# Optimization experiments

Hardware: AMD Instinct MI355X
Metric: run time of the kernel (lower is better)

Reference implementation:

```python
"""One inference step of a 2-layer hybrid causal decoder trunk built from parallel gated branches.

Each layer applies sandwich RMSNorm around every sub-layer:
  x += 0.5 * post1(SwiGLU_1(pre1(x)))                       (macaron half-step FFN)
  h  = pre_m(x); z = h @ w_in    single combined projection whose columns are partitioned into
       attention q/k/v | short-conv B, C, xin | gMLP u, v | conformer GLU pair | 4 branch gates
  A: dilated sliding-window attention, head groups (window, dilation) = (128,1), (512,4), (2048,16),
     4 heads of dim 64 each, ALiBi distance penalty; outputs of the same head slot in the three
     groups are merged with weights proportional to their softmax denominators -> w_out_a
  B: short gated conv      w_out_b( Bg * dwconv3( Cg * xin ) )
  C: chunked gMLP gating   w_out_c( u * (W_s LN(v) + b) ), chunks of 128 positions,
     lower-triangular 128x128 W_s per head group (4 groups of 128 channels)
  D: conformer conv module GLU -> causal depthwise conv (width 31) -> LayerNorm -> swish -> w_out_d
  x += post_m( w_o( sum_i sigmoid(gate_i) * branch_i ) )
  x += 0.5 * post2(SwiGLU_2(pre2(x)))

Inputs:
  x_prompt (BATCH, SEQ, D_MODEL)            positions 0..SEQ-1
  x_sample (DEC_BATCH, DEC_SEQ, D_MODEL)    positions PAST_LEN..PAST_LEN+DEC_SEQ-1
  cache_attn_w128 / w512 / w2048 (DEPTH, DEC_BATCH, min(W, PAST_LEN), 2, 4, 64)
        K (index 0) and V (index 1) rows of positions PAST_LEN-min(W,PAST_LEN)..PAST_LEN-1
  state_conv_b (DEPTH, DEC_BATCH, 2, 512)   last 2 rows of Cg*xin
  state_conv_d (DEPTH, DEC_BATCH, 30, 512)  last 30 GLU output rows
  weights, each stacked over a leading DEPTH axis.
Returns the tuple:
  y_prompt (BATCH, SEQ, D_MODEL), y_sample (DEC_BATCH, DEC_SEQ, D_MODEL),
  new_attn_w128_prompt, new_attn_w512_prompt, new_attn_w2048_prompt : (DEPTH, BATCH, min(W, SEQ), 2, 4, 64)
  new_attn_w128_sample, new_attn_w512_sample, new_attn_w2048_sample : (DEPTH, DEC_BATCH, DEC_SEQ, 2, 4, 64)
  new_conv_b_prompt (DEPTH, BATCH, 2, 512), new_conv_b_sample (DEPTH, DEC_BATCH, 2, 512),
  new_gmlp_v_sample (DEPTH, DEC_BATCH, DEC_SEQ, 512)   normalised v rows of the newly opened chunk,
  new_conv_d_prompt (DEPTH, BATCH, 30, 512), new_conv_d_sample (DEPTH, DEC_BATCH, 30, 512)
"""
import jax, jax.numpy as jnp
from jax import lax
import numpy as np

D_MODEL = 1024
BATCH = 4
SEQ = 4096
DEPTH = 2
DEC_BATCH = 128
DEC_SEQ = 8
PAST_LEN = 2048

HEAD_DIM = 64
A_GROUPS = ((128, 1), (512, 4), (2048, 16))
A_HPG = 4
A_HEADS = A_HPG * len(A_GROUPS)
A_WIDTH = A_HEADS * HEAD_DIM
A_OUT = A_HPG * HEAD_DIM
B_WIDTH = D_MODEL // 2
B_CONV = 3
C_WIDTH = D_MODEL // 2
C_CHUNK = 128
C_GROUPS = 4
C_GDIM = C_WIDTH // C_GROUPS
D_WIDTH = D_MODEL // 2
D_CONV = 31
D_FF = 2816
N_BRANCH = 4
IN_SPLITS = (A_WIDTH, A_WIDTH, A_WIDTH, B_WIDTH, B_WIDTH, B_WIDTH, C_WIDTH, C_WIDTH, 2 * D_WIDTH, N_BRANCH * D_MODEL)
IN_COLS = sum(IN_SPLITS)
EPS = 1e-6


def _rmsnorm(x, g):
    xf = x.astype(jnp.float32)
    y = xf * lax.rsqrt(jnp.mean(xf * xf, axis=-1, keepdims=True) + EPS)
    return (y * g.astype(jnp.float32)).astype(x.dtype)


def _layernorm(x, g, b):
    xf = x.astype(jnp.float32)
    mu = jnp.mean(xf, axis=-1, keepdims=True)
    xc = xf - mu
    var = jnp.mean(xc * xc, axis=-1, keepdims=True)
    return (xc * lax.rsqrt(var + EPS) * g.astype(jnp.float32) + b.astype(jnp.float32)).astype(x.dtype)


def _swiglu(x, wg, wu, wd):
    return (jax.nn.silu(x @ wg) * (x @ wu)) @ wd


def _half_ffn(x, pre_g, post_g, wg, wu, wd):
    return x + 0.5 * _rmsnorm(_swiglu(_rmsnorm(x, pre_g), wg, wu, wd), post_g)


def _alibi_slopes():
    return jnp.exp2(-8.0 * jnp.arange(1, A_HEADS + 1, dtype=jnp.float32) / A_HEADS)


def _dwconv(xpad, w):
    c = xpad.shape[-1]
    return lax.conv_general_dilated(xpad, w[:, None, :], window_strides=(1,), padding='VALID',
                                    dimension_numbers=('NWC', 'WIO', 'NWC'), feature_group_count=c)


def _softmax_with_lse(s):
    m = jnp.max(s, axis=-1, keepdims=True)
    p = jnp.exp(s - m)
    den = jnp.sum(p, axis=-1, keepdims=True)
    return p / den, (m + jnp.log(den))[..., 0]


def _dilated_prompt(q, k, v, window, dil, slopes):
    n, s_len, h, dh = q.shape
    nk = window // dil
    ln = s_len // dil
    nblk = -(-ln // nk)
    lp = nblk * nk

    def to_blocks(t):
        t = t.reshape(n, ln, dil, h, dh).transpose(0, 2, 1, 3, 4)
        t = jnp.pad(t, ((0, 0), (0, 0), (0, lp - ln), (0, 0), (0, 0)))
        return t.reshape(n, dil, nblk, nk, h, dh)

    def with_prev(t):
        prev = jnp.pad(t, ((0, 0), (0, 0), (1, 0), (0, 0), (0, 0), (0, 0)))[:, :, :-1]
        return jnp.concatenate([prev, t], axis=3)

    qb = to_blocks(q)
    kk = with_prev(to_blocks(k))
    vv = with_prev(to_blocks(v))
    s = jnp.einsum('brnqhd,brnkhd->brnhqk', qb, kk).astype(jnp.float32) * (dh ** -0.5)
    rel = nk + jnp.arange(nk)[:, None] - jnp.arange(2 * nk)[None, :]
    kidx = jnp.arange(nblk)[:, None] * nk - nk + jnp.arange(2 * nk)[None, :]
    valid = ((rel >= 0) & (rel <= nk))[None] & (kidx >= 0)[:, None, :]
    bias = -slopes[:, None, None] * (dil * rel).astype(jnp.float32)
    s = jnp.where(valid[:, None], s + bias, -jnp.inf)
    p, lse = _softmax_with_lse(s)
    o = jnp.einsum('brnhqk,brnkhd->brnqhd', p, vv.astype(jnp.float32))
    o = o.reshape(n, dil, lp, h, dh)[:, :, :ln].transpose(0, 2, 1, 3, 4).reshape(n, s_len, h, dh)
    lse = lse.transpose(0, 1, 2, 4, 3).reshape(n, dil, lp, h)[:, :, :ln].transpose(0, 2, 1, 3).reshape(n, s_len, h)
    return o, lse


def _dilated_sample(q, k_new, v_new, k_buf, v_buf, window, dil, slopes):
    n, t_len, h, dh = q.shape
    nk = window // dil
    lw = k_buf.shape[1]
    kk = jnp.concatenate([k_buf, k_new], axis=1)
    vv = jnp.concatenate([v_buf, v_new], axis=1)
    steps = jnp.arange(nk + 1)
    idx = lw + jnp.arange(t_len)[:, None] - dil * steps[None, :]
    valid = idx >= 0
    idx = jnp.maximum(idx, 0)
    kg = kk[:, idx]
    vg = vv[:, idx]
    s = jnp.einsum('bthd,btkhd->bhtk', q, kg).astype(jnp.float32) * (dh ** -0.5)
    bias = -slopes[:, None, None] * (dil * steps).astype(jnp.float32)[None, None, :]
    s = jnp.where(valid[None, None], s + bias, -jnp.inf)
    p, lse = _softmax_with_lse(s)
    o = jnp.einsum('bhtk,btkhd->bthd', p, vg.astype(jnp.float32))
    return o, lse.transpose(0, 2, 1)


def _mixer(h, W, l, st, prompt):
    n, t_len, _ = h.shape
    cuts = [int(c) for c in np.cumsum(IN_SPLITS)[:-1]]
    z = h @ W['w_in'][l]
    q, k, v, b_gate, c_gate, b_in, u, gv, glu_in, gates = jnp.split(z, cuts, axis=-1)

    q = q.reshape(n, t_len, A_HEADS, HEAD_DIM)
    k = k.reshape(n, t_len, A_HEADS, HEAD_DIM)
    v = v.reshape(n, t_len, A_HEADS, HEAD_DIM)
    slopes = _alibi_slopes()
    outs, lses, new_attn = [], [], []
    for g, (win, dil) in enumerate(A_GROUPS):
        hs = slice(g * A_HPG, (g + 1) * A_HPG)
        qg, kg, vg = q[:, :, hs], k[:, :, hs], v[:, :, hs]
        if prompt:
            o, lse = _dilated_prompt(qg, kg, vg, win, dil, slopes[hs])
            keep = min(win, t_len)
            new_attn.append(jnp.stack([kg[:, t_len - keep:], vg[:, t_len - keep:]], axis=2))
        else:
            buf = st[0][g]
            o, lse = _dilated_sample(qg, kg, vg, buf[:, :, 0], buf[:, :, 1], win, dil, slopes[hs])
            new_attn.append(jnp.stack([kg, vg], axis=2))
        outs.append(o)
        lses.append(lse)
    wts = jax.nn.softmax(jnp.stack(lses, axis=0), axis=0)
    attn = jnp.sum(wts[..., None] * jnp.stack(outs, axis=0), axis=0)
    br_a = attn.reshape(n, t_len, A_OUT).astype(h.dtype) @ W['w_out_a'][l]

    zc = c_gate * b_in
    prev_b = jnp.zeros((n, B_CONV - 1, B_WIDTH), h.dtype) if prompt else st[1]
    zpad = jnp.concatenate([prev_b, zc], axis=1)
    br_b = (b_gate * _dwconv(zpad, W['conv_b_w'][l])) @ W['w_out_b'][l]
    new_b = zpad[:, -(B_CONV - 1):]

    vn = _layernorm(gv, W['gmlp_ln_g'][l], W['gmlp_ln_b'][l])
    ws = jnp.where(jnp.tril(jnp.ones((C_CHUNK, C_CHUNK), dtype=bool)), W['gmlp_ws'][l], 0)
    if prompt:
        vr = vn.reshape(n, t_len // C_CHUNK, C_CHUNK, C_GROUPS, C_GDIM)
        mixed = jnp.einsum('gts,bnsgc->bntgc', ws, vr) + W['gmlp_b'][l].T[None, None, :, :, None]
    else:
        vr = vn.reshape(n, t_len, C_GROUPS, C_GDIM)
        mixed = jnp.einsum('gts,bsgc->btgc', ws[:, :t_len, :t_len], vr) + W['gmlp_b'][l][:, :t_len].T[None, :, :, None]
    br_c = (u * mixed.reshape(n, t_len, C_WIDTH)) @ W['w_out_c'][l]

    a_half, g_half = jnp.split(glu_in, 2, axis=-1)
    glu = a_half * jax.nn.sigmoid(g_half)
    prev_d = jnp.zeros((n, D_CONV - 1, D_WIDTH), h.dtype) if prompt else st[2]
    gpad = jnp.concatenate([prev_d, glu], axis=1)
    dc = _dwconv(gpad, W['conv_d_w'][l]) + W['conv_d_b'][l]
    br_d = jax.nn.silu(_layernorm(dc, W['conv_d_ln_g'][l], W['conv_d_ln_b'][l])) @ W['w_out_d'][l]
    new_d = gpad[:, -(D_CONV - 1):]

    gs = jax.nn.sigmoid(gates).reshape(n, t_len, N_BRANCH, D_MODEL)
    merged = gs[:, :, 0] * br_a + gs[:, :, 1] * br_b + gs[:, :, 2] * br_c + gs[:, :, 3] * br_d
    y = merged @ W['w_o'][l]
    return y, new_attn, new_b, vn, new_d


def _layer(x, W, l, st, prompt):
    x = _half_ffn(x, W['ffn1_pre_g'][l], W['ffn1_post_g'][l], W['ffn1_w_gate'][l], W['ffn1_w_up'][l], W['ffn1_w_down'][l])
    y, new_attn, new_b, vn, new_d = _mixer(_rmsnorm(x, W['mix_pre_g'][l]), W, l, st, prompt)
    x = x + _rmsnorm(y, W['mix_post_g'][l])
    x = _half_ffn(x, W['ffn2_pre_g'][l], W['ffn2_post_g'][l], W['ffn2_w_gate'][l], W['ffn2_w_up'][l], W['ffn2_w_down'][l])
    return x, new_attn, new_b, vn, new_d


def setup_inputs(seed: int = 0) -> dict:
    key = jax.random.key(seed)
    keys = list(jax.random.split(key, 64))

    def nrm(shape, scale):
        return jax.random.normal(keys.pop(), shape, jnp.float32) * scale

    def gain(width):
        return 1.0 + nrm((DEPTH, width), 0.02)

    inp = {}
    inp['x_prompt'] = nrm((BATCH, SEQ, D_MODEL), 1.0)
    inp['x_sample'] = nrm((DEC_BATCH, DEC_SEQ, D_MODEL), 1.0)
    for win, _ in A_GROUPS:
        inp['cache_attn_w' + str(win)] = nrm((DEPTH, DEC_BATCH, min(win, PAST_LEN), 2, A_HPG, HEAD_DIM), 1.0)
    inp['state_conv_b'] = nrm((DEPTH, DEC_BATCH, B_CONV - 1, B_WIDTH), 1.0)
    inp['state_conv_d'] = nrm((DEPTH, DEC_BATCH, D_CONV - 1, D_WIDTH), 0.5)
    inp['ffn1_pre_g'] = gain(D_MODEL)
    inp['ffn1_post_g'] = gain(D_MODEL)
    inp['ffn1_w_gate'] = nrm((DEPTH, D_MODEL, D_FF), D_MODEL ** -0.5)
    inp['ffn1_w_up'] = nrm((DEPTH, D_MODEL, D_FF), D_MODEL ** -0.5)
    inp['ffn1_w_down'] = nrm((DEPTH, D_FF, D_MODEL), D_FF ** -0.5)
    inp['mix_pre_g'] = gain(D_MODEL)
    inp['mix_post_g'] = gain(D_MODEL)
    inp['w_in'] = nrm((DEPTH, D_MODEL, IN_COLS), D_MODEL ** -0.5)
    inp['w_out_a'] = nrm((DEPTH, A_OUT, D_MODEL), A_OUT ** -0.5)
    inp['conv_b_w'] = nrm((DEPTH, B_CONV, B_WIDTH), B_CONV ** -0.5)
    inp['w_out_b'] = nrm((DEPTH, B_WIDTH, D_MODEL), B_WIDTH ** -0.5)
    inp['gmlp_ln_g'] = gain(C_WIDTH)
    inp['gmlp_ln_b'] = nrm((DEPTH, C_WIDTH), 0.02)
    inp['gmlp_ws'] = nrm((DEPTH, C_GROUPS, C_CHUNK, C_CHUNK), C_CHUNK ** -0.5)
    inp['gmlp_b'] = 1.0 + nrm((DEPTH, C_GROUPS, C_CHUNK), 0.05)
    inp['w_out_c'] = nrm((DEPTH, C_WIDTH, D_MODEL), C_WIDTH ** -0.5)
    inp['conv_d_w'] = nrm((DEPTH, D_CONV, D_WIDTH), D_CONV ** -0.5)
    inp['conv_d_b'] = nrm((DEPTH, D_WIDTH), 0.02)
    inp['conv_d_ln_g'] = gain(D_WIDTH)
    inp['conv_d_ln_b'] = nrm((DEPTH, D_WIDTH), 0.02)
    inp['w_out_d'] = nrm((DEPTH, D_WIDTH, D_MODEL), D_WIDTH ** -0.5)
    inp['w_o'] = nrm((DEPTH, D_MODEL, D_MODEL), D_MODEL ** -0.5)
    inp['ffn2_pre_g'] = gain(D_MODEL)
    inp['ffn2_post_g'] = gain(D_MODEL)
    inp['ffn2_w_gate'] = nrm((DEPTH, D_MODEL, D_FF), D_MODEL ** -0.5)
    inp['ffn2_w_up'] = nrm((DEPTH, D_MODEL, D_FF), D_MODEL ** -0.5)
    inp['ffn2_w_down'] = nrm((DEPTH, D_FF, D_MODEL), D_FF ** -0.5)
    return inp


def reference(x_prompt, x_sample, cache_attn_w128, cache_attn_w512, cache_attn_w2048, state_conv_b, state_conv_d,
              ffn1_pre_g, ffn1_post_g, ffn1_w_gate, ffn1_w_up, ffn1_w_down, mix_pre_g, mix_post_g, w_in,
              w_out_a, conv_b_w, w_out_b, gmlp_ln_g, gmlp_ln_b, gmlp_ws, gmlp_b, w_out_c, conv_d_w, conv_d_b,
              conv_d_ln_g, conv_d_ln_b, w_out_d, w_o, ffn2_pre_g, ffn2_post_g, ffn2_w_gate, ffn2_w_up, ffn2_w_down):
    W = dict(ffn1_pre_g=ffn1_pre_g, ffn1_post_g=ffn1_post_g, ffn1_w_gate=ffn1_w_gate, ffn1_w_up=ffn1_w_up,
             ffn1_w_down=ffn1_w_down, mix_pre_g=mix_pre_g, mix_post_g=mix_post_g, w_in=w_in, w_out_a=w_out_a,
             conv_b_w=conv_b_w, w_out_b=w_out_b, gmlp_ln_g=gmlp_ln_g, gmlp_ln_b=gmlp_ln_b, gmlp_ws=gmlp_ws,
             gmlp_b=gmlp_b, w_out_c=w_out_c, conv_d_w=conv_d_w, conv_d_b=conv_d_b, conv_d_ln_g=conv_d_ln_g,
             conv_d_ln_b=conv_d_ln_b, w_out_d=w_out_d, w_o=w_o, ffn2_pre_g=ffn2_pre_g, ffn2_post_g=ffn2_post_g,
             ffn2_w_gate=ffn2_w_gate, ffn2_w_up=ffn2_w_up, ffn2_w_down=ffn2_w_down)
    attn_caches = (cache_attn_w128, cache_attn_w512, cache_attn_w2048)
    yp, ys = x_prompt, x_sample
    pa = [[] for _ in A_GROUPS]
    sa = [[] for _ in A_GROUPS]
    pb, sb, sc, pd, sd = [], [], [], [], []
    for l in range(DEPTH):
        yp, na, nb, _, nd = _layer(yp, W, l, None, True)
        for g in range(len(A_GROUPS)):
            pa[g].append(na[g])
        pb.append(nb)
        pd.append(nd)
        st = ([c[l] for c in attn_caches], state_conv_b[l], state_conv_d[l])
        ys, na, nb, vn, nd = _layer(ys, W, l, st, False)
        for g in range(len(A_GROUPS)):
            sa[g].append(na[g])
        sb.append(nb)
        sc.append(vn)
        sd.append(nd)
    new_attn_w128_prompt = jnp.stack(pa[0], axis=0)
    new_attn_w512_prompt = jnp.stack(pa[1], axis=0)
    new_attn_w2048_prompt = jnp.stack(pa[2], axis=0)
    new_attn_w128_sample = jnp.stack(sa[0], axis=0)
    new_attn_w512_sample = jnp.stack(sa[1], axis=0)
    new_attn_w2048_sample = jnp.stack(sa[2], axis=0)
    new_conv_b_prompt = jnp.stack(pb, axis=0)
    new_conv_b_sample = jnp.stack(sb, axis=0)
    new_gmlp_v_sample = jnp.stack(sc, axis=0)
    new_conv_d_prompt = jnp.stack(pd, axis=0)
    new_conv_d_sample = jnp.stack(sd, axis=0)
    return (yp, ys, new_attn_w128_prompt, new_attn_w512_prompt, new_attn_w2048_prompt,
            new_attn_w128_sample, new_attn_w512_sample, new_attn_w2048_sample,
            new_conv_b_prompt, new_conv_b_sample, new_gmlp_v_sample, new_conv_d_prompt, new_conv_d_sample)
```

## Files before the change

### kernel.hip

```cpp
#include <hip/hip_runtime.h>
#include <cstdio>
#include <cstdint>

#ifndef MK_N_LAUNCHES
#define MK_N_LAUNCHES 1
#endif

#define GAS __attribute__((address_space(1)))
#define LAS __attribute__((address_space(3)))
typedef unsigned short bf16;
typedef unsigned v4u __attribute__((ext_vector_type(4)));
typedef unsigned v2u __attribute__((ext_vector_type(2)));
typedef float f32x4 __attribute__((ext_vector_type(4)));
typedef float f32x2 __attribute__((ext_vector_type(2)));
typedef short bf16x8 __attribute__((ext_vector_type(8)));
typedef short s16x4 __attribute__((ext_vector_type(4)));
typedef GAS unsigned gu32;

constexpr int TP = 16384, TS = 1024, T = TP + TS, DM = 1024, FF = 2816, ZP = 9984, BRP = 1792, SEQ = 4096, NSEQ = 128, DSEQ = 8;
constexpr int ZQ = 0, ZK = 768, ZV = 1536, ZBG = 2304, ZCG = 2816, ZBI = 3328, ZU = 3840, ZGV = 4352, ZGA = 4864, ZGG = 5376, ZGT = 5888;
constexpr int BR_A = 0, BR_B = 256, BR_C = 768, BR_D = 1280;
constexpr float EPS = 1e-6f, LOG2E = 1.4426950408889634f, LN2 = 0.6931471805599453f;
constexpr size_t O_YP = 0, O_YS = 16777216, O_A128P = 17825792, O_A512P = 18350080, O_A2048P = 20447232, O_A128S = 28835840, O_A512S = 29884416,
                 O_A2048S = 30932992, O_CBP = 31981568, O_CBS = 31989760, O_GVS = 32251904, O_CDP = 33300480, O_CDS = 33423360, O_END = 37355520;
enum { I_XP = 0, I_XS, I_C128, I_C512, I_C2048, I_SB, I_SD, I_F1PRE, I_F1POST, I_F1G, I_F1U, I_F1D, I_MPRE, I_MPOST, I_WIN, I_WOA, I_CBW, I_WOB, I_GLG, I_GLB,
       I_GWS, I_GB, I_WOC, I_CDW, I_CDB, I_CDLG, I_CDLB, I_WOD, I_WO, I_F2PRE, I_F2POST, I_F2G, I_F2U, I_F2D, N_IN };
constexpr size_t MiB = 1u << 20;
constexpr size_t WS_CTL = 0, CTL_ZERO_BYTES = 1 * MiB;
constexpr size_t WS_W = 2 * MiB, W_LSTRIDE = 64 * MiB, W_GU1 = 0, W_D1 = 12 * MiB, W_IN = 18 * MiB, W_OUT = 38 * MiB, W_O = 42 * MiB, W_GU2 = 44 * MiB, W_D2 = 56 * MiB;
constexpr size_t WS_XN = 130 * MiB, WS_ACT = 164 * MiB, WS_F = 258 * MiB, WS_Z = 326 * MiB, WS_OP = 658 * MiB, WS_LSE = 682 * MiB, WS_BR = 683 * MiB,
                 WS_MG32 = 743 * MiB, WS_MG = 811 * MiB, WS_END = 845 * MiB;
constexpr int CW_TMO = 0, CW_BAR = 4096;
constexpr int LDS_BYTES = 147456, MISC_OFF = LDS_BYTES - 256;
constexpr int NWAVES = 8, NTHR = 512;
constexpr int NPHASE = 25;

#define LDS_WAIT() asm volatile("s_waitcnt lgkmcnt(0)" ::: "memory")
#define VM_WAIT() asm volatile("s_waitcnt vmcnt(0)" ::: "memory")
#define RLX_AGENT __ATOMIC_RELAXED, __HIP_MEMORY_SCOPE_AGENT
__device__ __forceinline__ unsigned cvt_pk_bf16(float lo, float hi) { unsigned r; asm volatile("v_cvt_pk_bf16_f32 %0, %1, %2" : "=v"(r) : "v"(lo), "v"(hi)); return r; }
__device__ __forceinline__ float bf_lo(unsigned w) { return __uint_as_float(w << 16); }
__device__ __forceinline__ float bf_hi(unsigned w) { return __uint_as_float(w & 0xffff0000u); }
__device__ __forceinline__ float bf1(bf16 h) { return __uint_as_float((unsigned)h << 16); }
__device__ __forceinline__ float fexp2(float x) { return __builtin_amdgcn_exp2f(x); }
__device__ __forceinline__ float frcp(float x) { return __builtin_amdgcn_rcpf(x); }
__device__ __forceinline__ float sigmoidf_(float x) { return frcp(1.0f + fexp2(-LOG2E * x)); }
__device__ __forceinline__ float wave_sum(float v) {
#pragma unroll
    for (int o = 1; o < 64; o <<= 1) v += __shfl_xor(v, o);
    return v;
}
__device__ __forceinline__ void unpack8(const v4u w, float (&f)[8]) {
    f[0] = bf_lo(w.x); f[1] = bf_hi(w.x); f[2] = bf_lo(w.y); f[3] = bf_hi(w.y); f[4] = bf_lo(w.z); f[5] = bf_hi(w.z); f[6] = bf_lo(w.w); f[7] = bf_hi(w.w);
}
__device__ __forceinline__ v4u pack8(const float (&f)[8]) { v4u w; w.x = cvt_pk_bf16(f[0], f[1]); w.y = cvt_pk_bf16(f[2], f[3]); w.z = cvt_pk_bf16(f[4], f[5]); w.w = cvt_pk_bf16(f[6], f[7]); return w; }

namespace pg8 {
typedef unsigned short bf16_t;
typedef unsigned u32x4 __attribute__((ext_vector_type(4)));
constexpr int BM = 256, BK = 64, HALF = 128, HTB = HALF * BK * 2, STAGE_BYTES = 8 * HTB, NXCD = 8, WGM = 8;
__host__ __device__ __forceinline__ int lds_byte(int r, int c) { const int st = (r >> 4) * 2 + (c >> 5), rr = r & 15, cc = c & 31, ob = rr * 64 + cc * 2; return st * 1024 + (ob ^ (((ob >> 9) & 1) << 5)); }
__host__ __device__ __forceinline__ void stage_rc(int b, int& R, int& C) { const int st = b / 1024, sb = b % 1024, swz = sb ^ (((sb >> 9) & 1) << 5); R = (st >> 1) * 16 + swz / 64; C = (st & 1) * 32 + (swz % 64) / 2; }
__host__ __device__ __forceinline__ int perm32(int rho) { const int n = rho >> 4, i = rho & 15; return 8 * (i >> 2) + 4 * n + (i & 3); }
struct Unit { int pm, pn; };
template <int K_, int LDA_, int LDB_> struct Gemm { const bf16_t* A; const bf16_t* Bt; static constexpr int K = K_, lda = LDA_, ldb = LDB_; };
template <int M_, int N_> struct StaticOrder {
    static constexpr int nM = M_ / BM, nN = N_ / BM, nwg = nM * nN; int G, c;
    __host__ __device__ void init(int G_, int c_) { G = G_; c = c_; }
    __host__ __device__ bool next(int i, Unit& u) const {
        const long L = (long)i * G + c; if (L >= nwg) return false;
        int wgid = (int)L; { const int q = nwg / NXCD, r = nwg % NXCD, xcd = wgid % NXCD, off = wgid / NXCD; wgid = (xcd < r ? xcd * (q + 1) : r * (q + 1) + (xcd - r) * q) + off; }
        const int nig = WGM * nN, gid = wgid / nig, fm = gid * WGM, gsz = (nM - fm) < WGM ? (nM - fm) : WGM;
        u.pm = fm + ((wgid % nig) % gsz); u.pn = (wgid % nig) / gsz; return true;
    }
};
struct EpiSwiGLU {
    static constexpr bool PERM = true;
    bf16_t* O; int ldc;
    __device__ __forceinline__ void operator()(const f32x4 (&acc)[2][2][4][2], const Unit& u, int wr, int wc, int fr, int fq) const {
        const int row0 = u.pm * BM + wr * 64 + fr, col0 = u.pn * HALF + wc * 32 + 8 * fq;
#pragma unroll
        for (int ai = 0; ai < 2; ++ai)
#pragma unroll
            for (int m = 0; m < 4; ++m) {
                float o[8];
#pragma unroll
                for (int n = 0; n < 2; ++n)
#pragma unroll
                    for (int e = 0; e < 4; ++e) { const float g = acc[ai][0][m][n][e], up = acc[ai][1][m][n][e]; o[4 * n + e] = g * up * frcp(1.0f + fexp2(-LOG2E * g)); }
                *(u32x4*)(O + (size_t)(row0 + ai * HALF + m * 16) * ldc + col0) = pack8(o);
            }
    }
};
struct EpiZ {
    static constexpr bool PERM = true;
    bf16_t* O; int ldc; int sig_from;
    __device__ __forceinline__ void operator()(const f32x4 (&acc)[2][2][4][2], const Unit& u, int wr, int wc, int fr, int fq) const {
        const int row0 = u.pm * BM + wr * 64 + fr, col0 = u.pn * BM + wc * 32 + 8 * fq;
        const bool sg = u.pn >= sig_from;
#pragma unroll
        for (int ai = 0; ai < 2; ++ai)
#pragma unroll
            for (int m = 0; m < 4; ++m)
#pragma unroll
                for (int bj = 0; bj < 2; ++bj) {
                    float o[8];
#pragma unroll
                    for (int n = 0; n < 2; ++n)
#pragma unroll
                        for (int e = 0; e < 4; ++e) { const float v = acc[ai][bj][m][n][e]; o[4 * n + e] = v; }
                    if (sg) {
#pragma unroll
                        for (int e = 0; e < 8; ++e) o[e] = frcp(1.0f + fexp2(-LOG2E * o[e]));
                    }
                    *(u32x4*)(O + (size_t)(row0 + ai * HALF + m * 16) * ldc + col0 + bj * HALF) = pack8(o);
                }
    }
};
struct EpiF32 {
    static constexpr bool PERM = false;
    float* O; int ldc;
    __device__ __forceinline__ void operator()(const f32x4 (&acc)[2][2][4][2], const Unit& u, int wr, int wc, int fr, int fq) const {
        const int row0 = u.pm * BM + wr * 64 + fr, col0 = u.pn * BM + wc * 32 + 4 * fq;
#pragma unroll
        for (int ai = 0; ai < 2; ++ai)
#pragma unroll
            for (int m = 0; m < 4; ++m)
#pragma unroll
                for (int bj = 0; bj < 2; ++bj)
#pragma unroll
                    for (int n = 0; n < 2; ++n) *(f32x4*)(O + (size_t)(row0 + ai * HALF + m * 16) * ldc + col0 + bj * HALF + n * 16) = acc[ai][bj][m][n];
    }
};
template <int MODE> struct EpiGate {
    static constexpr bool PERM = false;
    float* S; bf16_t* OB; const bf16_t* sg; int ldg;
    __device__ __forceinline__ void operator()(const f32x4 (&acc)[2][2][4][2], const Unit& u, int wr, int wc, int fr, int fq) const {
        const int row0 = u.pm * BM + wr * 64 + fr, col0 = u.pn * BM + wc * 32 + 4 * fq;
#pragma unroll
        for (int ai = 0; ai < 2; ++ai)
#pragma unroll
            for (int m = 0; m < 4; ++m)
#pragma unroll
                for (int bj = 0; bj < 2; ++bj)
#pragma unroll
                    for (int n = 0; n < 2; ++n) {
                        const size_t r = (size_t)(row0 + ai * HALF + m * 16); const int c = col0 + bj * HALF + n * 16;
                        const v2u gw = *(const v2u*)(sg + r * ldg + c);
                        f32x4 v = acc[ai][bj][m][n]; v[0] *= bf_lo(gw.x); v[1] *= bf_hi(gw.x); v[2] *= bf_lo(gw.y); v[3] *= bf_hi(gw.y);
                        if (MODE != 0) v += *(const f32x4*)(S + r * DM + c);
                        if (MODE != 2) *(f32x4*)(S + r * DM + c) = v;
                        else { v2u w; w.x = cvt_pk_bf16(v[0], v[1]); w.y = cvt_pk_bf16(v[2], v[3]); *(v2u*)(OB + r * DM + c) = w; }
                    }
    }
};

template <class Epi, class Sched, class GemmT>
__device__ __forceinline__ void gemm_phase(LAS unsigned char* lds, const GemmT g, const Sched& S, const Epi& E, int tid_in) {
    const int tid = tid_in, wid = __builtin_amdgcn_readfirstlane(tid >> 6), lane = tid & 63, wr = wid >> 2, wc = wid & 3, fr = lane & 15, fq = lane >> 4;
    constexpr int K = GemmT::K, nt = K / BK;
    unsigned voffA[2], voffB[2];
#pragma unroll
    for (int i = 0; i < 2; ++i) { int R, C; stage_rc(tid * 16 + i * 8192, R, C); const int Rb = Epi::PERM ? ((R & ~31) + perm32(R & 31)) : R;
        voffA[i] = (unsigned)(R * GemmT::lda + C) * 2u; voffB[i] = (unsigned)(Rb * GemmT::ldb + C) * 2u; }
    constexpr size_t kstep = (size_t)(BK * 2);
    constexpr size_t hA = (size_t)HALF * GemmT::lda * 2, hB = (size_t)HALF * GemmT::ldb * 2;
    constexpr size_t tA = 2 * hA, tB = 2 * hB;
    const unsigned ldsw = (unsigned)wid * 1024u;
    const int aoff = lds_byte(wr * 64 + fr, fq * 8), boff = lds_byte(wc * 32 + fr, fq * 8);
#define PG8_SA(b, h) (((b) * 2 + (h)) * HTB)
#define PG8_SB(b, h) ((4 + (b) * 2 + (h)) * HTB)
#define PG8_STAGE(bufoff, gbase, voff) do { _Pragma("unroll") for (int _i = 0; _i < 2; ++_i) \
        __builtin_amdgcn_global_load_lds((const unsigned*)((const char*)(gbase) + (voff)[_i]), (LAS unsigned*)(lds + (bufoff) + ldsw + _i * 8192), 16, 0, 0); } while (0)
#define PG8_LDA(dst, b, h) do { _Pragma("unroll") for (int m = 0; m < 4; ++m) _Pragma("unroll") for (int k = 0; k < 2; ++k) dst[m][k] = *(const LAS bf16x8*)(lds + PG8_SA(b, h) + aoff + m * 2048 + k * 1024); } while (0)
#define PG8_LDB(dst, b, h) do { _Pragma("unroll") for (int n = 0; n < 2; ++n) _Pragma("unroll") for (int k = 0; k < 2; ++k) dst[n][k] = *(const LAS bf16x8*)(lds + PG8_SB(b, h) + boff + n * 2048 + k * 1024); } while (0)
#define PG8_MMA(ai, bj, At, Bt) do { __builtin_amdgcn_s_setprio(1); _Pragma("unroll") for (int m = 0; m < 4; ++m) _Pragma("unroll") for (int n = 0; n < 2; ++n) _Pragma("unroll") for (int k = 0; k < 2; ++k) \
        acc[ai][bj][m][n] = __builtin_amdgcn_mfma_f32_16x16x32_bf16(Bt[n][k], At[m][k], acc[ai][bj][m][n], 0, 0, 0); __builtin_amdgcn_s_setprio(0); } while (0)
#define PG8_WAIT_V(n) asm volatile("s_waitcnt vmcnt(" #n ")" ::: "memory")
#define PG8_WAIT_L(n) asm volatile("s_waitcnt lgkmcnt(" #n ")" ::: "memory")
#define PG8_BAR __builtin_amdgcn_s_barrier()
#define PG8_SCHED __builtin_amdgcn_sched_barrier(0)
    Unit cur, nxt; int ui = 0;
    if (!S.next(0, cur)) return;
    f32x4 acc[2][2][4][2];
#pragma unroll
    for (int a = 0; a < 2; ++a)
#pragma unroll
        for (int b = 0; b < 2; ++b)
#pragma unroll
            for (int m = 0; m < 4; ++m)
#pragma unroll
                for (int n = 0; n < 2; ++n) acc[a][b][m][n] = (f32x4){0.f, 0.f, 0.f, 0.f};
    bf16x8 At[4][2], B0[2][2], B1[2][2];
    const char* cA = (const char*)g.A + (size_t)cur.pm * tA; const char* cB = (const char*)g.Bt + (size_t)cur.pn * tB;
    PG8_STAGE(PG8_SB(0, 0), cB, voffB); PG8_STAGE(PG8_SB(0, 1), cB + hB, voffB); PG8_STAGE(PG8_SA(0, 0), cA, voffA); PG8_STAGE(PG8_SA(0, 1), cA + hA, voffA);
    if (wr == 1) PG8_BAR;
    PG8_WAIT_V(2); PG8_BAR;
    PG8_STAGE(PG8_SB(1, 0), cB + kstep, voffB); PG8_STAGE(PG8_SA(1, 0), cA + kstep, voffA); PG8_STAGE(PG8_SB(1, 1), cB + hB + kstep, voffB);
    PG8_WAIT_V(6); PG8_BAR;
    for (;;) {
        const bool has_next = S.next(ui + 1, nxt);
        const char* nA = has_next ? (const char*)g.A + (size_t)nxt.pm * tA : cA; const char* nB = has_next ? (const char*)g.Bt + (size_t)nxt.pn * tB : cB;
        for (int t = 0; t < nt; t += 2) {
            const bool last = (t == nt - 2);
            const char* a1 = cA + (size_t)(t + 1) * kstep;
            const char* a2 = last ? nA : cA + (size_t)(t + 2) * kstep; const char* b2 = last ? nB : cB + (size_t)(t + 2) * kstep;
            const char* a3 = a2 + kstep; const char* b3 = b2 + kstep;
            PG8_LDB(B0, 0, 0); PG8_LDB(B1, 0, 1); PG8_SCHED; PG8_LDA(At, 0, 0); PG8_STAGE(PG8_SA(1, 1), a1 + hA, voffA);
            PG8_WAIT_V(8); PG8_WAIT_L(0); PG8_BAR; PG8_MMA(0, 0, At, B0); PG8_MMA(0, 1, At, B1); PG8_BAR; PG8_SCHED;
            PG8_LDA(At, 0, 1); PG8_STAGE(PG8_SB(0, 0), b2, voffB); PG8_STAGE(PG8_SB(0, 1), b2 + hB, voffB); PG8_STAGE(PG8_SA(0, 0), a2, voffA);
            PG8_WAIT_V(8); PG8_WAIT_L(0); PG8_BAR; PG8_MMA(1, 0, At, B0); PG8_MMA(1, 1, At, B1); PG8_BAR; PG8_SCHED;
            PG8_LDB(B0, 1, 0); PG8_LDB(B1, 1, 1); PG8_SCHED; PG8_LDA(At, 1, 0); PG8_STAGE(PG8_SA(0, 1), a2 + hA, voffA);
            PG8_WAIT_V(8); PG8_WAIT_L(0); PG8_BAR; PG8_MMA(0, 0, At, B0); PG8_MMA(0, 1, At, B1); PG8_BAR; PG8_SCHED;
            PG8_LDA(At, 1, 1); PG8_STAGE(PG8_SB(1, 0), b3, voffB); PG8_STAGE(PG8_SB(1, 1), b3 + hB, voffB); PG8_STAGE(PG8_SA(1, 0), a3, voffA);
            PG8_WAIT_V(8); PG8_WAIT_L(0); PG8_BAR; PG8_MMA(1, 0, At, B0); PG8_MMA(1, 1, At, B1); PG8_BAR; PG8_SCHED;
        }
        if (wr == 0) PG8_BAR;
        E(acc, cur, wr, wc, fr, fq);
        if (!has_next) break;
#pragma unroll
        for (int a = 0; a < 2; ++a)
#pragma unroll
            for (int b = 0; b < 2; ++b)
#pragma unroll
                for (int m = 0; m < 4; ++m)
#pragma unroll
                    for (int n = 0; n < 2; ++n) acc[a][b][m][n] = (f32x4){0.f, 0.f, 0.f, 0.f};
        cur = nxt; cA = nA; cB = nB; ++ui;
        if (wr == 1) PG8_BAR;
    }
    PG8_WAIT_V(0);
    PG8_BAR;
#undef PG8_SA
#undef PG8_SB
#undef PG8_STAGE
#undef PG8_LDA
#undef PG8_LDB
#undef PG8_MMA
#undef PG8_WAIT_V
#undef PG8_WAIT_L
#undef PG8_BAR
#undef PG8_SCHED
}
}

#define XB_TMO      128
#define XB_XCNT(j)  (256  + 64 * (j))
#define XB_XSUB(j)  (1280 + 64 * (j))
#define XB_XGEN(j)  (2304 + 64 * (j))
#define XB_TOP      3328
#define XB_TOPGEN   3392
#define XCD_BAR_WORDS 3456
#define XB_SPIN_CAP (1u << 18)
__device__ __forceinline__ unsigned xb_ld(unsigned* p)              { return __hip_atomic_load(p, __ATOMIC_RELAXED, __HIP_MEMORY_SCOPE_AGENT); }
__device__ __forceinline__ unsigned xb_add(unsigned* p, unsigned v) { return __hip_atomic_fetch_add(p, v, __ATOMIC_RELAXED, __HIP_MEMORY_SCOPE_AGENT); }
__device__ __forceinline__ unsigned xb_xcc_id() { return (unsigned)__builtin_amdgcn_s_getreg((3 << 11) | 20) & 0xFu; }
#define XB_SPIN(cond, bar) do { unsigned _sp = 0; while (cond) { __builtin_amdgcn_s_sleep(1); \
    if ((++_sp & 255u) == 0u) { if (xb_ld(&(bar)[XB_TMO])) break; if (_sp > XB_SPIN_CAP) { atomicAdd(&(bar)[XB_TMO], 1u); break; } } } } while (0)
struct XcdBarrier { unsigned* bar; unsigned x; volatile LAS unsigned* st; };
__device__ __forceinline__ XcdBarrier xcd_barrier_post(unsigned* bar, volatile LAS unsigned* st) {
    XcdBarrier b; b.bar = bar; b.x = xb_xcc_id(); b.st = st;
    if (threadIdx.x == 0) (void)xb_add(&bar[XB_XCNT(b.x)], 1u);
    return b;
}
__device__ __forceinline__ void xcd_barrier_complete(unsigned* bar, unsigned x, unsigned& nloc, unsigned& nx) {
    const unsigned G = gridDim.x * gridDim.y * gridDim.z;
    unsigned sum, cnt, mine, sp = 0u;
    for (;;) {
        sum = 0u; cnt = 0u; mine = 0u;
#pragma unroll
        for (unsigned j = 0; j < 16; ++j) { const unsigned c = xb_ld(&bar[XB_XCNT(j)]); sum += c; cnt += (c > 0u) ? 1u : 0u; mine = (j == x) ? c : mine; }
        if (sum == G) break;
        __builtin_amdgcn_s_sleep(1);
        if ((++sp & 255u) == 0u) { if (xb_ld(&bar[XB_TMO])) break; if (sp > XB_SPIN_CAP) { atomicAdd(&bar[XB_TMO], 1u); break; } }
    }
    nloc = mine > 0u ? mine : 1u; nx = cnt > 0u ? cnt : 1u;
}
__device__ __forceinline__ void xcd_barrier(const XcdBarrier& b) {
    asm volatile("s_waitcnt vmcnt(0)" ::: "memory");
    __syncthreads();
    if (threadIdx.x == 0) {
        unsigned* bar = b.bar;
        __builtin_amdgcn_s_waitcnt(0);
        unsigned nloc = b.st[0], nx = b.st[1];
        if (nloc == 0u) { xcd_barrier_complete(bar, b.x, nloc, nx); b.st[0] = nloc; b.st[1] = nx; }
        const unsigned old = xb_add(&bar[XB_XSUB(b.x)], 1u);
        const unsigned gen = old / nloc;
        if (old + 1u == (gen + 1u) * nloc) {
            __builtin_amdgcn_fence(__ATOMIC_RELEASE, "agent");
            asm volatile("s_waitcnt vmcnt(0)" ::: "memory");
            const unsigned og = xb_add(&bar[XB_TOP], 1u);
            const unsigned tg = og / nx;
            if (og + 1u == (tg + 1u) * nx) xb_add(&bar[XB_TOPGEN], 1u);
            else XB_SPIN(xb_ld(&bar[XB_TOPGEN]) == tg, bar);
            __builtin_amdgcn_fence(__ATOMIC_ACQUIRE, "agent");
            xb_add(&bar[XB_XGEN(b.x)], 1u);
            asm volatile("s_waitcnt vmcnt(0)" ::: "memory");
        } else {
            XB_SPIN(xb_ld(&bar[XB_XGEN(b.x)]) == gen, bar);
            __builtin_amdgcn_fence(__ATOMIC_ACQUIRE, "agent");
            asm volatile("s_waitcnt vmcnt(0)" ::: "memory");
        }
    }
    __syncthreads();
}

struct Args { const float* in[N_IN]; float* out; unsigned char* ws; };
typedef const float* const __attribute__((address_space(4))) * in_table_t;
struct Frame {
    LAS unsigned char* lds;
    int tid, lane, wave, G, bid;
    float* out; unsigned char* ws; in_table_t in;
    __device__ __forceinline__ float* X() const { return out; }
    __device__ __forceinline__ bf16* XN() const { return (bf16*)(ws + WS_XN); }
    __device__ __forceinline__ bf16* ACT() const { return (bf16*)(ws + WS_ACT); }
    __device__ __forceinline__ bf16* Z() const { return (bf16*)(ws + WS_Z); }
    __device__ __forceinline__ bf16* OP() const { return (bf16*)(ws + WS_OP); }
    __device__ __forceinline__ bf16* BR() const { return (bf16*)(ws + WS_BR); }
    __device__ __forceinline__ bf16* MG() const { return (bf16*)(ws + WS_MG); }
    __device__ __forceinline__ float* Fb() const { return (float*)(ws + WS_F); }
    __device__ __forceinline__ float* LSE() const { return (float*)(ws + WS_LSE); }
    __device__ __forceinline__ float* MG32() const { return (float*)(ws + WS_MG32); }
    __device__ __forceinline__ const float* inp(int i) const { return in[i]; }
};
__device__ __forceinline__ bf16* wptr(const Frame& F, int l, size_t off) { return (bf16*)(F.ws + WS_W + (size_t)l * W_LSTRIDE + off); }

__device__ __forceinline__ void tr_item(const float* W, int N, int k0, int n0, bf16* WT, size_t drow0, int ldk, int koff, LAS float* scr, int lane) {
#pragma unroll 8
    for (int i = 0; i < 32; ++i) { const int kk = 2 * i + (lane >> 5); scr[kk * 33 + (lane & 31)] = W[(size_t)(k0 + kk) * N + n0 + (lane & 31)]; }
    LDS_WAIT(); asm volatile("" ::: "memory");
    const int c = lane & 7;
#pragma unroll
    for (int j = 0; j < 4; ++j) { const int n = (lane >> 3) + 8 * j; const LAS float* s = scr + (8 * c) * 33 + n;
        v4u o; o.x = cvt_pk_bf16(s[0 * 33], s[1 * 33]); o.y = cvt_pk_bf16(s[2 * 33], s[3 * 33]); o.z = cvt_pk_bf16(s[4 * 33], s[5 * 33]); o.w = cvt_pk_bf16(s[6 * 33], s[7 * 33]);
        *(GAS v4u*)(WT + (drow0 + n) * (size_t)ldk + koff + k0 + 8 * c) = o; }
    LDS_WAIT(); asm volatile("" ::: "memory");
}
__device__ __forceinline__ void rms_row_to_bf16(const float* xrow, const float* g, bf16* orow, float* xcopy, int lane) {
    const f32x4* xr = (const f32x4*)xrow + lane;
    f32x4 v[4]; float s = 0.f;
#pragma unroll
    for (int j = 0; j < 4; ++j) { v[j] = xr[64 * j]; s += (v[j].x * v[j].x + v[j].y * v[j].y) + (v[j].z * v[j].z + v[j].w * v[j].w); }
    const float r = 1.0f / sqrtf(wave_sum(s) * (1.f / DM) + EPS);
#pragma unroll
    for (int j = 0; j < 4; ++j) {
        if (xcopy) ((f32x4*)xcopy + lane)[64 * j] = v[j];
        const f32x4 gg = ((const f32x4*)g + lane)[64 * j];
        v2u w; w.x = cvt_pk_bf16(v[j].x * r * gg.x, v[j].y * r * gg.y); w.y = cvt_pk_bf16(v[j].z * r * gg.z, v[j].w * r * gg.w);
        ((v2u*)orow + lane)[64 * j] = w;
    }
}
__device__ __forceinline__ void p0_prologue(const Frame& F) {
    LAS float* scr = (LAS float*)(F.lds + F.wave * 16384);
    const int gw = F.bid * NWAVES + F.wave, NGW = F.G * NWAVES;
    constexpr int PER_LAYER = 14848;
    for (int it = gw; it < 2 * PER_LAYER; it += NGW) {
        const int l = it / PER_LAYER; int r = it % PER_LAYER;
        const float* W; int K, N, ldk, koff = 0, mode = 0; size_t dst;
        if (r < 1408) { W = F.inp(I_F1G) + (size_t)l * DM * FF; K = DM; N = FF; ldk = DM; dst = W_GU1; mode = 1; }
        else if ((r -= 1408) < 1408) { W = F.inp(I_F1U) + (size_t)l * DM * FF; K = DM; N = FF; ldk = DM; dst = W_GU1; mode = 2; }
        else if ((r -= 1408) < 1408) { W = F.inp(I_F1D) + (size_t)l * FF * DM; K = FF; N = DM; ldk = FF; dst = W_D1; }
        else if ((r -= 1408) < 4992) { W = F.inp(I_WIN) + (size_t)l * DM * ZP; K = DM; N = ZP; ldk = DM; dst = W_IN; }
        else if ((r -= 4992) < 128) { W = F.inp(I_WOA) + (size_t)l * 256 * DM; K = 256; N = DM; ldk = BRP; koff = BR_A; dst = W_OUT; }
        else if ((r -= 128) < 256) { W = F.inp(I_WOB) + (size_t)l * 512 * DM; K = 512; N = DM; ldk = BRP; koff = BR_B; dst = W_OUT; }
        else if ((r -= 256) < 256) { W = F.inp(I_WOC) + (size_t)l * 512 * DM; K = 512; N = DM; ldk = BRP; koff = BR_C; dst = W_OUT; }
        else if ((r -= 256) < 256) { W = F.inp(I_WOD) + (size_t)l * 512 * DM; K = 512; N = DM; ldk = BRP; koff = BR_D; dst = W_OUT; }
        else if ((r -= 256) < 512) { W = F.inp(I_WO) + (size_t)l * DM * DM; K = DM; N = DM; ldk = DM; dst = W_O; }
        else if ((r -= 512) < 1408) { W = F.inp(I_F2G) + (size_t)l * DM * FF; K = DM; N = FF; ldk = DM; dst = W_GU2; mode = 1; }
        else if ((r -= 1408) < 1408) { W = F.inp(I_F2U) + (size_t)l * DM * FF; K = DM; N = FF; ldk = DM; dst = W_GU2; mode = 2; }
        else { r -= 1408; W = F.inp(I_F2D) + (size_t)l * FF * DM; K = FF; N = DM; ldk = FF; dst = W_D2; }
        (void)K;
        const int nblk = N / 32, kb = r / nblk, nb = r % nblk, k0 = 64 * kb, n0 = 32 * nb;
        const size_t drow0 = mode == 0 ? (size_t)n0 : (size_t)((n0 / 128) * 256 + (n0 % 128) + (mode == 2 ? 128 : 0));
        tr_item(W, N, k0, n0, wptr(F, l, dst), drow0, ldk, koff, scr, F.lane);
    }
    for (int m = gw; m < T; m += NGW) {
        const float* src = m < TP ? F.inp(I_XP) + (size_t)m * DM : F.inp(I_XS) + (size_t)(m - TP) * DM;
        rms_row_to_bf16(src, F.inp(I_F1PRE), F.XN() + (size_t)m * DM, F.X() + (size_t)m * DM, F.lane);
    }
}
__device__ __forceinline__ void norm_phase(const Frame& F, const float* gpost, float scale, const float* gpre) {
    const int gw = F.bid * NWAVES + F.wave, NGW = F.G * NWAVES;
    for (int m = gw; m < T; m += NGW) {
        const f32x4* fr = (const f32x4*)(F.Fb() + (size_t)m * DM) + F.lane; f32x4* xr = (f32x4*)(F.X() + (size_t)m * DM) + F.lane;
        f32x4 f[4], x[4]; float s = 0.f;
#pragma unroll
        for (int j = 0; j < 4; ++j) { f[j] = fr[64 * j]; x[j] = xr[64 * j]; s += (f[j].x * f[j].x + f[j].y * f[j].y) + (f[j].z * f[j].z + f[j].w * f[j].w); }
        const float r = scale / sqrtf(wave_sum(s) * (1.f / DM) + EPS); float s2 = 0.f;
#pragma unroll
        for (int j = 0; j < 4; ++j) { const f32x4 gg = ((const f32x4*)gpost + F.lane)[64 * j]; x[j] = x[j] + f[j] * gg * r; xr[64 * j] = x[j];
            s2 += (x[j].x * x[j].x + x[j].y * x[j].y) + (x[j].z * x[j].z + x[j].w * x[j].w); }
        if (gpre) {
            const float r2 = 1.0f / sqrtf(wave_sum(s2) * (1.f / DM) + EPS);
#pragma unroll
            for (int j = 0; j < 4; ++j) { const f32x4 gg = ((const f32x4*)gpre + F.lane)[64 * j];
                v2u w; w.x = cvt_pk_bf16(x[j].x * r2 * gg.x, x[j].y * r2 * gg.y); w.y = cvt_pk_bf16(x[j].z * r2 * gg.z, x[j].w * r2 * gg.w);
                ((v2u*)(F.XN() + (size_t)m * DM) + F.lane)[64 * j] = w; }
        }
    }
}

__device__ __forceinline__ float alibi_slope(int head) { return exp2f(-8.0f * (float)(head + 1) / 12.0f); }

constexpr int AT_STRIDE = 144, AT_VOFF = 256 * AT_STRIDE;
__device__ __forceinline__ void attn_prompt_unit(const Frame& F, int u) {
    const int g = u >> 9; int rem = u & 511; const int b = rem >> 7; rem &= 127; const int hh = rem >> 5; const int blk = rem & 31;
    const int dsh = 2 * g, d = 1 << dsh, nbs = 5 - dsh;
    const int r = blk >> nbs, jb = blk & ((1 << nbs) - 1);
    const int head = 4 * g + hh;
    const bf16* Zb = F.Z() + (size_t)(b * SEQ) * ZP;
    const int tid = F.tid, lane = F.lane, w = F.wave;
#pragma unroll
    for (int i = 0; i < 8; ++i) {
        const int it = tid + i * NTHR; const int which = it >> 11, kap = (it >> 3) & 255, ch = it & 7;
        const int ik = 128 * (jb - 1) + kap;
        v4u v = (v4u){0u, 0u, 0u, 0u};
        if (ik >= 0) v = *(const v4u*)(Zb + (size_t)(r + d * ik) * ZP + (which ? ZV : ZK) + head * 64 + ch * 8);
        *(LAS v4u*)(F.lds + which * AT_VOFF + kap * AT_STRIDE + ch * 16) = v;
    }
    __syncthreads();
    const int q = lane & 15, h = lane >> 4;
    const int tq = r + d * (128 * jb + 16 * w + q);
    const bf16* qp = Zb + (size_t)tq * ZP + ZQ + head * 64;
    bf16x8 qf[2];
    qf[0] = *(const bf16x8*)(qp + 8 * h); qf[1] = *(const bf16x8*)(qp + 32 + 8 * h);
    const int kt0 = w & ~1;
    f32x4 sc[10];
#pragma unroll
    for (int i = 0; i < 10; ++i) {
        f32x4 a = (f32x4){0.f, 0.f, 0.f, 0.f};
#pragma unroll
        for (int s = 0; s < 2; ++s) {
            const bf16x8 kf = *(const LAS bf16x8*)(F.lds + ((kt0 + i) * 16 + q) * AT_STRIDE + 64 * s + 16 * h);
            a = __builtin_amdgcn_mfma_f32_16x16x32_bf16(kf, qf[s], a, 0, 0, 0);
        }
        sc[i] = a;
    }
    const float c1 = 0.125f * LOG2E, c2 = alibi_slope(head) * (float)d * LOG2E;
    const int kq = 128 + 16 * w + q;
    float mx = -INFINITY;
#pragma unroll
    for (int i = 0; i < 10; ++i)
#pragma unroll
        for (int e = 0; e < 4; ++e) {
            const int kap = 16 * (kt0 + i) + 4 * h + e; const int rel = kq - kap;
            const bool valid = (rel >= 0) && (rel <= 128) && (jb > 0 || kap >= 128);
            const float v = valid ? sc[i][e] * c1 - c2 * (float)rel : -INFINITY;
            sc[i][e] = v; mx = fmaxf(mx, v);
        }
    mx = fmaxf(mx, __shfl_xor(mx, 16)); mx = fmaxf(mx, __shfl_xor(mx, 32));
    float sum = 0.f;
#pragma unroll
    for (int i = 0; i < 10; ++i)
#pragma unroll
        for (int e = 0; e < 4; ++e) { const float p = fexp2(sc[i][e] - mx); sc[i][e] = p; sum += p; }
    sum += __shfl_xor(sum, 16); sum += __shfl_xor(sum, 32);
    f32x4 o[4];
#pragma unroll
    for (int dt = 0; dt < 4; ++dt) o[dt] = (f32x4){0.f, 0.f, 0.f, 0.f};
    const LAS unsigned char* vb = F.lds + AT_VOFF + (16 * kt0 + 4 * h + (q >> 2)) * AT_STRIDE + (lane & 3) * 8;
#pragma unroll
    for (int ks = 0; ks < 5; ++ks) {
        v4u pw; pw.x = cvt_pk_bf16(sc[2 * ks][0], sc[2 * ks][1]); pw.y = cvt_pk_bf16(sc[2 * ks][2], sc[2 * ks][3]);
        pw.z = cvt_pk_bf16(sc[2 * ks + 1][0], sc[2 * ks + 1][1]); pw.w = cvt_pk_bf16(sc[2 * ks + 1][2], sc[2 * ks + 1][3]);
        const bf16x8 pf = __builtin_bit_cast(bf16x8, pw);
#pragma unroll
        for (int dt = 0; dt < 4; ++dt) {
            const s16x4 lo = __builtin_amdgcn_ds_read_tr16_b64_v4i16((LAS s16x4*)(vb + (32 * ks) * AT_STRIDE + dt * 32));
            const s16x4 hi = __builtin_amdgcn_ds_read_tr16_b64_v4i16((LAS s16x4*)(vb + (32 * ks + 16) * AT_STRIDE + dt * 32));
            const bf16x8 vf = (bf16x8){lo[0], lo[1], lo[2], lo[3], hi[0], hi[1], hi[2], hi[3]};
            o[dt] = __builtin_amdgcn_mfma_f32_16x16x32_bf16(vf, pf, o[dt], 0, 0, 0);
        }
    }
    const float inv = 1.0f / sum;
    const size_t orow = (size_t)(b * SEQ + tq);
#pragma unroll
    for (int dt = 0; dt < 4; ++dt) {
        v2u wv; wv.x = cvt_pk_bf16(o[dt][0] * inv, o[dt][1] * inv); wv.y = cvt_pk_bf16(o[dt][2] * inv, o[dt][3] * inv);
        *(v2u*)(F.OP() + orow * 768 + head * 64 + 16 * dt + 4 * h) = wv;
    }
    if (h == 0) F.LSE()[orow * 12 + head] = (mx + log2f(sum)) * LN2;
    __syncthreads();
}
__device__ __forceinline__ void attn_merge_phase(const Frame& F) {
    const int gt = F.bid * NTHR + F.tid, NGT = F.G * NTHR;
    for (int it = gt; it < TP * 32; it += NGT) {
        const int t = it >> 5, slot = (it >> 3) & 3, ch = it & 7;
        const float l0 = F.LSE()[(size_t)t * 12 + slot], l1 = F.LSE()[(size_t)t * 12 + 4 + slot], l2 = F.LSE()[(size_t)t * 12 + 8 + slot];
        const float mx = fmaxf(l0, fmaxf(l1, l2));
        float w0 = fexp2((l0 - mx) * LOG2E), w1 = fexp2((l1 - mx) * LOG2E), w2 = fexp2((l2 - mx) * LOG2E);
        const float inv = 1.0f / (w0 + w1 + w2); w0 *= inv; w1 *= inv; w2 *= inv;
        float a[8], b[8], c[8], o[8];
        unpack8(*(const v4u*)(F.OP() + (size_t)t * 768 + slot * 64 + ch * 8), a);
        unpack8(*(const v4u*)(F.OP() + (size_t)t * 768 + (4 + slot) * 64 + ch * 8), b);
        unpack8(*(const v4u*)(F.OP() + (size_t)t * 768 + (8 + slot) * 64 + ch * 8), c);
#pragma unroll
        for (int e = 0; e < 8; ++e) o[e] = w0 * a[e] + w1 * b[e] + w2 * c[e];
        *(v4u*)(F.BR() + (size_t)t * BRP + BR_A + slot * 64 + ch * 8) = pack8(o);
    }
}
__device__ __forceinline__ void attn_sample_phase(const Frame& F, int l) {
    const int gw = F.bid * NWAVES + F.wave, NGW = F.G * NWAVES;
    const int lane = F.lane, lg = lane >> 4, li = lane & 15;
    for (int task = gw; task < NSEQ * 4 * DSEQ; task += NGW) {
        const int n = task >> 5, slot = (task >> 3) & 3, t = task & 7;
        const size_t rowq = (size_t)(TP + n * DSEQ + t);
        float m = -INFINITY, ls = 0.f; float ac[4] = {0.f, 0.f, 0.f, 0.f};
#pragma unroll 1
        for (int g = 0; g < 3; ++g) {
            const int head = 4 * g + slot, dsh = 2 * g, d = 1 << dsh, lw = 128 << dsh;
            const float* cache = F.inp(I_C128 + g) + ((size_t)(l * NSEQ + n) * lw) * 512 + slot * 64 + 4 * li;
            const v2u qw = *(const v2u*)(F.Z() + rowq * ZP + ZQ + head * 64 + 4 * li);
            const float c1 = 0.125f * LOG2E, c2 = alibi_slope(head) * (float)d * LOG2E;
            const float q0 = bf_lo(qw.x) * c1, q1 = bf_hi(qw.x) * c1, q2 = bf_lo(qw.y) * c1, q3 = bf_hi(qw.y) * c1;
            const int jn = (t >> dsh) + 1;
            for (int j0 = 0; j0 < jn; j0 += 4) {
                const int j = j0 + lg;
                if (j < jn) {
                    const size_t rk = (size_t)(TP + n * DSEQ + t - d * j);
                    const v2u kw = *(const v2u*)(F.Z() + rk * ZP + ZK + head * 64 + 4 * li), vw = *(const v2u*)(F.Z() + rk * ZP + ZV + head * 64 + 4 * li);
                    float s = q0 * bf_lo(kw.x) + q1 * bf_hi(kw.x) + q2 * bf_lo(kw.y) + q3 * bf_hi(kw.y);
                    s += __shfl_xor(s, 1); s += __shfl_xor(s, 2); s += __shfl_xor(s, 4); s += __shfl_xor(s, 8);
                    s -= c2 * (float)j;
                    const float mn = fmaxf(m, s), f = fexp2(m - mn), p = fexp2(s - mn);
                    ls = ls * f + p; ac[0] = ac[0] * f + p * bf_lo(vw.x); ac[1] = ac[1] * f + p * bf_hi(vw.x); ac[2] = ac[2] * f + p * bf_lo(vw.y); ac[3] = ac[3] * f + p * bf_hi(vw.y); m = mn;
                }
            }
            for (int j0 = jn; j0 <= 128; j0 += 16) {
                f32x4 kv[4], vv[4];
#pragma unroll
                for (int b = 0; b < 4; ++b) { const int j = j0 + 4 * b + lg; const int idx = lw + t - d * (j <= 128 ? j : 128);
                    kv[b] = *(const f32x4*)(cache + (size_t)idx * 512); vv[b] = *(const f32x4*)(cache + (size_t)idx * 512 + 256); }
#pragma unroll
                for (int b = 0; b < 4; ++b) { const int j = j0 + 4 * b + lg;
                    float s = q0 * kv[b].x + q1 * kv[b].y + q2 * kv[b].z + q3 * kv[b].w;
                    s += __shfl_xor(s, 1); s += __shfl_xor(s, 2); s += __shfl_xor(s, 4); s += __shfl_xor(s, 8);
                    s -= c2 * (float)j;
                    if (j <= 128) {
                        const float mn = fmaxf(m, s), f = fexp2(m - mn), p = fexp2(s - mn);
                        ls = ls * f + p; ac[0] = ac[0] * f + p * vv[b].x; ac[1] = ac[1] * f + p * vv[b].y; ac[2] = ac[2] * f + p * vv[b].z; ac[3] = ac[3] * f + p * vv[b].w; m = mn;
                    }
                }
            }
        }
        float M = fmaxf(m, __shfl_xor(m, 16)); M = fmaxf(M, __shfl_xor(M, 32));
        const float f = fexp2(m - M); ls *= f;
#pragma unroll
        for (int e = 0; e < 4; ++e) { ac[e] *= f; ac[e] += __shfl_xor(ac[e], 16); ac[e] += __shfl_xor(ac[e], 32); }
        ls += __shfl_xor(ls, 16); ls += __shfl_xor(ls, 32);
        if (lg == 0) { const float inv = 1.0f / ls; v2u w; w.x = cvt_pk_bf16(ac[0] * inv, ac[1] * inv); w.y = cvt_pk_bf16(ac[2] * inv, ac[3] * inv);
            *(v2u*)(F.BR() + rowq * BRP + BR_A + slot * 64 + 4 * li) = w; }
    }
}
__device__ __forceinline__ void branch_b_phase(const Frame& F, int l) {
    const int gt = F.bid * NTHR + F.tid, NGT = F.G * NTHR;
    const float* cw = F.inp(I_CBW) + (size_t)l * 3 * 512;
    for (int it = gt; it < T * 64; it += NGT) {
        const int row = it >> 6, c = (it & 63) * 8;
        float zc[3][8];
        const bool smp = row >= TP; const int p = smp ? (row - TP) & 7 : row & (SEQ - 1); const int n = (row - TP) >> 3;
#pragma unroll
        for (int k = 0; k < 3; ++k) {
            const int pp = p - 2 + k;
            if (pp >= 0) { float a[8], bb[8]; unpack8(*(const v4u*)(F.Z() + (size_t)(row - 2 + k) * ZP + ZCG + c), a); unpack8(*(const v4u*)(F.Z() + (size_t)(row - 2 + k) * ZP + ZBI + c), bb);
#pragma unroll
                for (int e = 0; e < 8; ++e) zc[k][e] = a[e] * bb[e]; }
            else if (smp) { const float* st = F.inp(I_SB) + ((size_t)(l * NSEQ + n) * 2 + (pp + 2)) * 512 + c; const f32x4 s0 = *(const f32x4*)st, s1 = *(const f32x4*)(st + 4);
                zc[k][0] = s0.x; zc[k][1] = s0.y; zc[k][2] = s0.z; zc[k][3] = s0.w; zc[k][4] = s1.x; zc[k][5] = s1.y; zc[k][6] = s1.z; zc[k][7] = s1.w; }
            else {
#pragma unroll
                for (int e = 0; e < 8; ++e) zc[k][e] = 0.f; }
        }
        float bg[8], o[8]; unpack8(*(const v4u*)(F.Z() + (size_t)row * ZP + ZBG + c), bg);
#pragma unroll
        for (int e = 0; e < 8; ++e) o[e] = bg[e] * (cw[c + e] * zc[0][e] + cw[512 + c + e] * zc[1][e] + cw[1024 + c + e] * zc[2][e]);
        *(v4u*)(F.BR() + (size_t)row * BRP + BR_B + c) = pack8(o);
        float* dst = nullptr;
        if (!smp && p >= SEQ - 2) dst = F.out + O_CBP + ((size_t)(l * 4 + (row >> 12)) * 2 + (p - (SEQ - 2))) * 512 + c;
        if (smp && p >= DSEQ - 2) dst = F.out + O_CBS + ((size_t)(l * NSEQ + n) * 2 + (p - (DSEQ - 2))) * 512 + c;
        if (dst) { *(f32x4*)dst = (f32x4){zc[2][0], zc[2][1], zc[2][2], zc[2][3]}; *(f32x4*)(dst + 4) = (f32x4){zc[2][4], zc[2][5], zc[2][6], zc[2][7]}; }
    }
}
__device__ __forceinline__ void kv_out_phase(const Frame& F, int l) {
    const int gt = F.bid * NTHR + F.tid, NGT = F.G * NTHR;
    constexpr int NROW = 4 * 2048 + TS;
    for (int it = gt; it < NROW * 192; it += NGT) {
        const int ri = it / 192, k = it % 192; const int kv = k / 96, head = (k % 96) >> 3, ch = k & 7, g = head >> 2, hh = head & 3;
        int row; float* dst;
        if (ri < 4 * 2048) {
            const int b = ri >> 11, pos = 2048 + (ri & 2047), keep = 128 << (2 * g);
            if (pos < SEQ - keep) continue;
            row = b * SEQ + pos;
            const size_t base = g == 0 ? O_A128P : (g == 1 ? O_A512P : O_A2048P);
            dst = F.out + base + (((size_t)(l * 4 + b) * keep + (pos - (SEQ - keep))) * 2 + kv) * 256 + hh * 64 + ch * 8;
        } else {
            const int rs = ri - 4 * 2048; row = TP + rs;
            const size_t base = g == 0 ? O_A128S : (g == 1 ? O_A512S : O_A2048S);
            dst = F.out + base + (((size_t)l * TS + rs) * 2 + kv) * 256 + hh * 64 + ch * 8;
        }
        float v[8]; unpack8(*(const v4u*)(F.Z() + (size_t)row * ZP + (kv ? ZV : ZK) + head * 64 + ch * 8), v);
        *(f32x4*)dst = (f32x4){v[0], v[1], v[2], v[3]}; *(f32x4*)(dst + 4) = (f32x4){v[4], v[5], v[6], v[7]};
    }
}
constexpr int CT_STRIDE = 272, CT_PART = 512 * CT_STRIDE;
__device__ __forceinline__ void branch_c_unit(const Frame& F, int l, int uc) {
    const int t0 = uc * 128, tid = F.tid, lane = F.lane, w = F.wave;
    const int s = tid & 127, gq = tid >> 7;
    const bf16* gv = F.Z() + (size_t)(t0 + s) * ZP + ZGV + gq * 128;
    LAS float* part = (LAS float*)(F.lds + CT_PART);
    float sm = 0.f, sq = 0.f;
#pragma unroll 4
    for (int c = 0; c < 16; ++c) { float v[8]; unpack8(*(const v4u*)(gv + c * 8), v);
#pragma unroll
        for (int e = 0; e < 8; ++e) { sm += v[e]; sq += v[e] * v[e]; } }
    part[(gq * 128 + s) * 2] = sm; part[(gq * 128 + s) * 2 + 1] = sq;
    __syncthreads();
    float ts = 0.f, tq = 0.f;
#pragma unroll
    for (int k = 0; k < 4; ++k) { ts += part[(k * 128 + s) * 2]; tq += part[(k * 128 + s) * 2 + 1]; }
    const float mean = ts * (1.f / 512.f), var = fmaxf(tq * (1.f / 512.f) - mean * mean, 0.f), rstd = 1.0f / sqrtf(var + EPS);
    const float* lg = F.inp(I_GLG) + (size_t)l * 512 + gq * 128; const float* lb = F.inp(I_GLB) + (size_t)l * 512 + gq * 128;
#pragma unroll 2
    for (int c = 0; c < 16; ++c) { float v[8]; unpack8(*(const v4u*)(gv + c * 8), v);
#pragma unroll
        for (int e = 0; e < 8; e += 2) { const unsigned pk = cvt_pk_bf16((v[e] - mean) * rstd * lg[c * 8 + e] + lb[c * 8 + e], (v[e + 1] - mean) * rstd * lg[c * 8 + e + 1] + lb[c * 8 + e + 1]);
            *(LAS bf16*)(F.lds + (gq * 128 + c * 8 + e) * CT_STRIDE + s * 2) = (bf16)(pk & 0xffffu);
            *(LAS bf16*)(F.lds + (gq * 128 + c * 8 + e + 1) * CT_STRIDE + s * 2) = (bf16)(pk >> 16); } }
    __syncthreads();
    const int q = lane & 15, h = lane >> 4; const int tt = 16 * w + q;
    const int nks = (w >> 1) + 1;
#pragma unroll 1
    for (int gg = 0; gg < 4; ++gg) {
        f32x4 acc[8];
#pragma unroll
        for (int ct = 0; ct < 8; ++ct) acc[ct] = (f32x4){0.f, 0.f, 0.f, 0.f};
        const float* wsr = F.inp(I_GWS) + (((size_t)l * 4 + gg) * 128 + tt) * 128;
        for (int ks = 0; ks < nks; ++ks) {
            const int s0 = 32 * ks + 8 * h;
            const f32x4 w0 = *(const f32x4*)(wsr + s0), w1 = *(const f32x4*)(wsr + s0 + 4);
            float wv[8] = {w0.x, w0.y, w0.z, w0.w, w1.x, w1.y, w1.z, w1.w};
#pragma unroll
            for (int e = 0; e < 8; ++e) wv[e] = (s0 + e <= tt) ? wv[e] : 0.f;
            const bf16x8 wf = __builtin_bit_cast(bf16x8, pack8(wv));
#pragma unroll
            for (int ct = 0; ct < 8; ++ct) {
                const bf16x8 vf = *(const LAS bf16x8*)(F.lds + (gg * 128 + 16 * ct + q) * CT_STRIDE + s0 * 2);
                acc[ct] = __builtin_amdgcn_mfma_f32_16x16x32_bf16(vf, wf, acc[ct], 0, 0, 0);
            }
        }
        const float bias = F.inp(I_GB)[((size_t)l * 4 + gg) * 128 + tt];
        const size_t row = (size_t)(t0 + tt);
#pragma unroll
        for (int ct = 0; ct < 8; ++ct) {
            const int cc = gg * 128 + 16 * ct + 4 * h;
            const v2u uw = *(const v2u*)(F.Z() + row * ZP + ZU + cc);
            v2u ow; ow.x = cvt_pk_bf16(bf_lo(uw.x) * (acc[ct][0] + bias), bf_hi(uw.x) * (acc[ct][1] + bias)); ow.y = cvt_pk_bf16(bf_lo(uw.y) * (acc[ct][2] + bias), bf_hi(uw.y) * (acc[ct][3] + bias));
            *(v2u*)(F.BR() + row * BRP + BR_C + cc) = ow;
        }
    }
    __syncthreads();
}
__device__ __forceinline__ void branch_c_sample_phase(const Frame& F, int l) {
    const int gw = F.bid * NWAVES + F.wave, NGW = F.G * NWAVES, lane = F.lane;
    const float* lg = F.inp(I_GLG) + (size_t)l * 512 + lane * 8; const float* lb = F.inp(I_GLB) + (size_t)l * 512 + lane * 8;
    const int gg = lane >> 4;
    for (int n = gw; n < NSEQ; n += NGW) {
        float vn[8][8];
#pragma unroll
        for (int t = 0; t < 8; ++t) {
            const size_t row = (size_t)(TP + n * DSEQ + t);
            float v[8]; unpack8(*(const v4u*)(F.Z() + row * ZP + ZGV + lane * 8), v);
            float sm = 0.f;
#pragma unroll
            for (int e = 0; e < 8; ++e) sm += v[e];
            const float mean = wave_sum(sm) * (1.f / 512.f); float sq = 0.f;
#pragma unroll
            for (int e = 0; e < 8; ++e) { v[e] -= mean; sq += v[e] * v[e]; }
            const float rstd = 1.0f / sqrtf(wave_sum(sq) * (1.f / 512.f) + EPS);
#pragma unroll
            for (int e = 0; e < 8; ++e) vn[t][e] = v[e] * rstd * lg[e] + lb[e];
            float* dst = F.out + O_GVS + ((size_t)(l * NSEQ + n) * DSEQ + t) * 512 + lane * 8;
            *(f32x4*)dst = (f32x4){vn[t][0], vn[t][1], vn[t][2], vn[t][3]}; *(f32x4*)(dst + 4) = (f32x4){vn[t][4], vn[t][5], vn[t][6], vn[t][7]};
        }
#pragma unroll
        for (int t = 0; t < 8; ++t) {
            const size_t row = (size_t)(TP + n * DSEQ + t);
            const float* wsr = F.inp(I_GWS) + (((size_t)l * 4 + gg) * 128 + t) * 128;
            const float bias = F.inp(I_GB)[((size_t)l * 4 + gg) * 128 + t];
            float mix[8];
#pragma unroll
            for (int e = 0; e < 8; ++e) mix[e] = bias;
#pragma unroll
            for (int s = 0; s <= t; ++s) { const float wv = wsr[s];
#pragma unroll
                for (int e = 0; e < 8; ++e) mix[e] += wv * vn[s][e]; }
            float u[8]; unpack8(*(const v4u*)(F.Z() + row * ZP + ZU + lane * 8), u);
#pragma unroll
            for (int e = 0; e < 8; ++e) mix[e] *= u[e];
            *(v4u*)(F.BR() + row * BRP + BR_C + lane * 8) = pack8(mix);
        }
    }
}
constexpr int DG_ROWB = 1024, DG_DC = 96 * DG_ROWB;
__device__ __forceinline__ void branch_d_unit(const Frame& F, int l, int ud) {
    const bool smp = ud >= 256; const int tid = F.tid, lane = F.lane, w = F.wave;
    const int b = ud >> 6, t0 = (ud & 63) * 64;
    const int n0 = (ud - 256) * 2;
    const int nrows = smp ? 76 : 94;
    for (int it = tid; it < nrows * 64; it += NTHR) {
        const int i = it >> 6, c = (it & 63) * 8;
        float gl[8];
        bool have = true; const float* stp = nullptr; size_t zrow = 0; float* dst = nullptr;
        if (!smp) { const int pos = t0 - 30 + i; if (pos < 0) have = false; else { zrow = (size_t)(b * SEQ + pos);
                if (i >= 30 && pos >= SEQ - 30) dst = F.out + O_CDP + ((size_t)(l * 4 + b) * 30 + (pos - (SEQ - 30))) * 512 + c; } }
        else { const int sq = i / 38, ii = i % 38, n = n0 + sq;
            if (ii < 30) stp = F.inp(I_SD) + ((size_t)(l * NSEQ + n) * 30 + ii) * 512 + c; else zrow = (size_t)(TP + n * DSEQ + (ii - 30));
            if (ii >= 8) dst = F.out + O_CDS + ((size_t)(l * NSEQ + n) * 30 + (ii - 8)) * 512 + c; }
        if (!have) {
#pragma unroll
            for (int e = 0; e < 8; ++e) gl[e] = 0.f;
        } else if (stp) { const f32x4 s0 = *(const f32x4*)stp, s1 = *(const f32x4*)(stp + 4);
            gl[0] = s0.x; gl[1] = s0.y; gl[2] = s0.z; gl[3] = s0.w; gl[4] = s1.x; gl[5] = s1.y; gl[6] = s1.z; gl[7] = s1.w;
        } else { float a[8], gg[8]; unpack8(*(const v4u*)(F.Z() + zrow * ZP + ZGA + c), a); unpack8(*(const v4u*)(F.Z() + zrow * ZP + ZGG + c), gg);
#pragma unroll
            for (int e = 0; e < 8; ++e) gl[e] = a[e] * sigmoidf_(gg[e]); }
        if (dst) { *(f32x4*)dst = (f32x4){gl[0], gl[1], gl[2], gl[3]}; *(f32x4*)(dst + 4) = (f32x4){gl[4], gl[5], gl[6], gl[7]}; }
        *(LAS v4u*)(F.lds + i * DG_ROWB + c * 2) = pack8(gl);
    }
    __syncthreads();
    float wk[31];
#pragma unroll
    for (int k = 0; k < 31; ++k) wk[k] = F.inp(I_CDW)[((size_t)l * 31 + k) * 512 + tid];
    const float cb = F.inp(I_CDB)[(size_t)l * 512 + tid];
    const float* lng = F.inp(I_CDLG) + (size_t)l * 512 + lane * 8; const float* lnb = F.inp(I_CDLB) + (size_t)l * 512 + lane * 8;
    LAS float* DC = (LAS float*)(F.lds + DG_DC);
    const int nblk = smp ? 2 : 8;
#pragma unroll 1
    for (int tb = 0; tb < nblk; ++tb) {
        const int rbase = smp ? tb * 38 : tb * 8;
        float gw[38];
#pragma unroll
        for (int i = 0; i < 38; ++i) gw[i] = bf1(*(const LAS bf16*)(F.lds + (rbase + i) * DG_ROWB + tid * 2));
#pragma unroll
        for (int o = 0; o < 8; ++o) { float dc = cb;
#pragma unroll
            for (int k = 0; k < 31; ++k) dc += wk[k] * gw[o + k];
            DC[o * 512 + tid] = dc; }
        __syncthreads();
        {
            const f32x4 a0 = *(const LAS f32x4*)(DC + w * 512 + lane * 8), a1 = *(const LAS f32x4*)(DC + w * 512 + lane * 8 + 4);
            float v[8] = {a0.x, a0.y, a0.z, a0.w, a1.x, a1.y, a1.z, a1.w};
            float sm = 0.f;
#pragma unroll
            for (int e = 0; e < 8; ++e) sm += v[e];
            const float mean = wave_sum(sm) * (1.f / 512.f); float sq = 0.f;
#pragma unroll
            for (int e = 0; e < 8; ++e) { v[e] -= mean; sq += v[e] * v[e]; }
            const float rstd = 1.0f / sqrtf(wave_sum(sq) * (1.f / 512.f) + EPS);
#pragma unroll
            for (int e = 0; e < 8; ++e) { const float y = v[e] * rstd * lng[e] + lnb[e]; v[e] = y * sigmoidf_(y); }
            const size_t row = smp ? (size_t)(TP + (n0 + tb) * DSEQ + w) : (size_t)(b * SEQ + t0 + tb * 8 + w);
            *(v4u*)(F.BR() + row * BRP + BR_D + lane * 8) = pack8(v);
        }
        __syncthreads();
    }
}

__device__ __forceinline__ Frame make_frame(LAS unsigned char* lds, float* out, unsigned char* ws) {
    Frame F; F.lds = lds;
    int tid = threadIdx.x; asm volatile("" : "+v"(tid));
    F.tid = tid; F.lane = tid & 63; F.wave = __builtin_amdgcn_readfirstlane(tid >> 6);
    int G = gridDim.x, bid = blockIdx.x; asm volatile("" : "+s"(G), "+s"(bid));
    F.G = G; F.bid = bid;
    in_table_t in = (in_table_t)__builtin_amdgcn_kernarg_segment_ptr();
    asm volatile("" : "+s"(out), "+s"(ws), "+s"(in));
    F.out = out; F.ws = ws; F.in = in;
    return F;
}
template <int K> __device__ __forceinline__ void run_phase(LAS unsigned char* lds, float* out_, unsigned char* ws_, int l) {
    const Frame F = make_frame(lds, out_, ws_);
    if constexpr (K == 0) { p0_prologue(F); }
    if constexpr (K == 1) { pg8::Gemm<DM, DM, DM> g{F.XN(), wptr(F, l, W_GU1)}; pg8::StaticOrder<T, 2 * FF> S; S.init(F.G, F.bid); pg8::EpiSwiGLU E{F.ACT(), FF}; pg8::gemm_phase(F.lds, g, S, E, F.tid); }
    if constexpr (K == 2) { pg8::Gemm<FF, FF, FF> g{F.ACT(), wptr(F, l, W_D1)}; pg8::StaticOrder<T, DM> S; S.init(F.G, F.bid); pg8::EpiF32 E{F.Fb(), DM}; pg8::gemm_phase(F.lds, g, S, E, F.tid); }
    if constexpr (K == 3) { norm_phase(F, F.inp(I_F1POST) + l * DM, 0.5f, F.inp(I_MPRE) + l * DM); }
    if constexpr (K == 4) { pg8::Gemm<DM, DM, DM> g{F.XN(), wptr(F, l, W_IN)}; pg8::StaticOrder<T, ZP> S; S.init(F.G, F.bid); pg8::EpiZ E{F.Z(), ZP, ZGT / 256}; pg8::gemm_phase(F.lds, g, S, E, F.tid); }
    if constexpr (K == 5) {
        attn_sample_phase(F, l);
        { const Frame F2 = make_frame(lds, out_, ws_); for (int u = F2.bid; u < 1536; u += F2.G) attn_prompt_unit(F2, u); }
        { const Frame F2 = make_frame(lds, out_, ws_); for (int u = (F2.bid + 128) % F2.G; u < 128; u += F2.G) branch_c_unit(F2, l, u); }
        { const Frame F2 = make_frame(lds, out_, ws_); for (int u = F2.G - 1 - F2.bid; u < 256 + 64; u += F2.G) branch_d_unit(F2, l, u); }
        { const Frame F2 = make_frame(lds, out_, ws_); branch_c_sample_phase(F2, l); }
        { const Frame F2 = make_frame(lds, out_, ws_); branch_b_phase(F2, l); }
        { const Frame F2 = make_frame(lds, out_, ws_); kv_out_phase(F2, l); }
    }
    if constexpr (K == 6) { attn_merge_phase(F); }
    if constexpr (K == 7) {
        { pg8::StaticOrder<T, DM> S; S.init(F.G, F.bid); const bf16* wo = wptr(F, l, W_OUT);
          pg8::Gemm<256, BRP, BRP> g{F.BR() + BR_A, wo + BR_A}; pg8::EpiGate<0> E{F.MG32(), F.MG(), F.Z() + ZGT, ZP}; pg8::gemm_phase(F.lds, g, S, E, F.tid); }
        { const Frame F2 = make_frame(lds, out_, ws_); pg8::StaticOrder<T, DM> S; S.init(F2.G, F2.bid); const bf16* wo = wptr(F2, l, W_OUT);
          pg8::Gemm<512, BRP, BRP> g{F2.BR() + BR_B, wo + BR_B}; pg8::EpiGate<1> E{F2.MG32(), F2.MG(), F2.Z() + ZGT + 1024, ZP}; pg8::gemm_phase(F2.lds, g, S, E, F2.tid); }
        { const Frame F2 = make_frame(lds, out_, ws_); pg8::StaticOrder<T, DM> S; S.init(F2.G, F2.bid); const bf16* wo = wptr(F2, l, W_OUT);
          pg8::Gemm<512, BRP, BRP> g{F2.BR() + BR_C, wo + BR_C}; pg8::EpiGate<1> E{F2.MG32(), F2.MG(), F2.Z() + ZGT + 2048, ZP}; pg8::gemm_phase(F2.lds, g, S, E, F2.tid); }
        { const Frame F2 = make_frame(lds, out_, ws_); pg8::StaticOrder<T, DM> S; S.init(F2.G, F2.bid); const bf16* wo = wptr(F2, l, W_OUT);
          pg8::Gemm<512, BRP, BRP> g{F2.BR() + BR_D, wo + BR_D}; pg8::EpiGate<2> E{F2.MG32(), F2.MG(), F2.Z() + ZGT + 3072, ZP}; pg8::gemm_phase(F2.lds, g, S, E, F2.tid); }
    }
    if constexpr (K == 8) { pg8::Gemm<DM, DM, DM> g{F.MG(), wptr(F, l, W_O)}; pg8::StaticOrder<T, DM> S; S.init(F.G, F.bid); pg8::EpiF32 E{F.Fb(), DM}; pg8::gemm_phase(F.lds, g, S, E, F.tid); }
    if constexpr (K == 9) { norm_phase(F, F.inp(I_MPOST) + l * DM, 1.0f, F.inp(I_F2PRE) + l * DM); }
    if constexpr (K == 10) { pg8::Gemm<DM, DM, DM> g{F.XN(), wptr(F, l, W_GU2)}; pg8::StaticOrder<T, 2 * FF> S; S.init(F.G, F.bid); pg8::EpiSwiGLU E{F.ACT(), FF}; pg8::gemm_phase(F.lds, g, S, E, F.tid); }
    if constexpr (K == 11) { pg8::Gemm<FF, FF, FF> g{F.ACT(), wptr(F, l, W_D2)}; pg8::StaticOrder<T, DM> S; S.init(F.G, F.bid); pg8::EpiF32 E{F.Fb(), DM}; pg8::gemm_phase(F.lds, g, S, E, F.tid); }
    if constexpr (K == 12) { norm_phase(F, F.inp(I_F2POST) + l * DM, 0.5f, l == 0 ? F.inp(I_F1PRE) + DM : nullptr); }
}
#if MK_N_LAUNCHES == 1
__global__ void __launch_bounds__(NTHR, 2) fwd_kernel(Args args) {
    extern __shared__ __attribute__((aligned(16))) unsigned char lds_raw[];
    LAS unsigned char* const lds = (LAS unsigned char*)lds_raw;
    volatile LAS unsigned* MISC = (volatile LAS unsigned*)(lds + MISC_OFF);
    if (threadIdx.x < 64) MISC[threadIdx.x] = 0u;
    __syncthreads();
    XcdBarrier bar = xcd_barrier_post((unsigned*)(args.ws + WS_CTL) + CW_BAR, MISC + 8);
#define SEAM() do { XcdBarrier b2 = bar; asm volatile("" : "+s"(b2.bar)); xcd_barrier(b2); } while (0)
#define PH(K) run_phase<K>(lds, args.out, args.ws, l)
    { const int l = 0; PH(0); SEAM(); }
#ifndef MK_LAYER_LOOP
    { const int l = 0; PH(1); SEAM(); PH(2); SEAM(); PH(3); SEAM(); PH(4); SEAM(); PH(5); SEAM(); PH(6); SEAM();
        PH(7); SEAM(); PH(8); SEAM(); PH(9); SEAM(); PH(10); SEAM(); PH(11); SEAM(); PH(12); SEAM(); }
    { const int l = 1; PH(1); SEAM(); PH(2); SEAM(); PH(3); SEAM(); PH(4); SEAM(); PH(5); SEAM(); PH(6); SEAM();
        PH(7); SEAM(); PH(8); SEAM(); PH(9); SEAM(); PH(10); SEAM(); PH(11); SEAM(); PH(12); }
#else
    for (int l = 0; l < 2; ++l) {
        PH(1); SEAM(); PH(2); SEAM(); PH(3); SEAM(); PH(4); SEAM(); PH(5); SEAM(); PH(6); SEAM();
        PH(7); SEAM(); PH(8); SEAM(); PH(9); SEAM(); PH(10); SEAM(); PH(11); SEAM(); PH(12); SEAM();
    }
#endif
#undef SEAM
#undef PH
}
#else
template <int K> __global__ void __launch_bounds__(NTHR, 2) phase_kernel(Args args, int l) {
    extern __shared__ __attribute__((aligned(16))) unsigned char lds_raw[];
    run_phase<K>((LAS unsigned char*)lds_raw, args.out, args.ws, l);
}
#endif

#if MK_N_LAUNCHES == 1
#define MAIN_KERNEL fwd_kernel
#else
#define MAIN_KERNEL phase_kernel<4>
template <int K> static void launch_phase(int grid, hipStream_t stream, const Args& a, int l) {
    (void)hipFuncSetAttribute((const void*)phase_kernel<K>, hipFuncAttributeMaxDynamicSharedMemorySize, LDS_BYTES);
    hipLaunchKernelGGL(phase_kernel<K>, dim3(grid), dim3(NTHR), LDS_BYTES, stream, a, l);
}
#endif
extern "C" void kernel_launch(void* const* d_in, const int* in_sizes, int n_in, void* d_out, int out_size, void* d_ws, size_t ws_size, hipStream_t stream) {
    static int grid = 0;
    if (grid == 0) {
        if (n_in != N_IN || (size_t)out_size != O_END || ws_size < WS_END) { fprintf(stderr, "kernel_launch: unexpected shapes (n_in %d out %d ws %zu)\n", n_in, out_size, ws_size); grid = -1; return; }
        int dev = 0, cus = 0, per_cu = 0;
        if (hipGetDevice(&dev) != hipSuccess || hipDeviceGetAttribute(&cus, hipDeviceAttributeMultiprocessorCount, dev) != hipSuccess) { grid = -1; return; }
        if (hipFuncSetAttribute((const void*)MAIN_KERNEL, hipFuncAttributeMaxDynamicSharedMemorySize, LDS_BYTES) != hipSuccess) { fprintf(stderr, "kernel_launch: hipFuncSetAttribute failed\n"); grid = -1; return; }
        if (hipOccupancyMaxActiveBlocksPerMultiprocessor(&per_cu, (const void*)MAIN_KERNEL, NTHR, LDS_BYTES) != hipSuccess || per_cu < 1) { fprintf(stderr, "kernel_launch: occupancy query says %d\n", per_cu); }
        (void)hipGetLastError();
        grid = cus;
    }
    if (grid < 0) return;
    (void)hipMemsetAsync((char*)d_ws + WS_CTL, 0, CTL_ZERO_BYTES, stream);
    Args a{};
    for (int i = 0; i < N_IN; ++i) a.in[i] = (const float*)d_in[i];
    a.out = (float*)d_out; a.ws = (unsigned char*)d_ws;
#if MK_N_LAUNCHES == 1
    hipLaunchKernelGGL(fwd_kernel, dim3(grid), dim3(NTHR), LDS_BYTES, stream, a);
#else
    launch_phase<0>(grid, stream, a, 0);
    for (int l = 0; l < 2; ++l) {
        launch_phase<1>(grid, stream, a, l); launch_phase<2>(grid, stream, a, l); launch_phase<3>(grid, stream, a, l); launch_phase<4>(grid, stream, a, l);
        launch_phase<5>(grid, stream, a, l); launch_phase<6>(grid, stream, a, l); launch_phase<7>(grid, stream, a, l); launch_phase<8>(grid, stream, a, l);
        launch_phase<9>(grid, stream, a, l); launch_phase<10>(grid, stream, a, l); launch_phase<11>(grid, stream, a, l); launch_phase<12>(grid, stream, a, l);
    }
#endif
}
```

Baseline: 3.540 ms.

## Fuse four gated branch-output GEMMs into one K=1792 GEMM with strip rows

The four per-branch output projections, each doing a read-modify-write of an fp32 accumulator, become a single GEMM over the full branch buffer. Gate ratios are precomputed in the Z epilogue, and a hook rescales the accumulator at branch boundaries so the running sum equals the gated sum. The N=1024 GEMMs now tile only the prompt rows and carry the 1024 sample rows as an extra 16-row strip per tile, which removes a partial tail wave. It also adds a permuted w_in layout and branchless masking in attention. The ratio trick clamps the gate logits and can lose precision in bf16.

```diff
diff --git a/kernel.hip b/kernel.hip
--- a/kernel.hip
+++ b/kernel.hip
@@ -17,7 +17,7 @@
 typedef short s16x4 __attribute__((ext_vector_type(4)));
 typedef GAS unsigned gu32;
 
-constexpr int TP = 16384, TS = 1024, T = TP + TS, DM = 1024, FF = 2816, ZP = 9984, BRP = 1792, SEQ = 4096, NSEQ = 128, DSEQ = 8;
+constexpr int TP = 16384, TS = 1024, T = TP + TS, DM = 1024, FF = 2816, ZN = 9984, ZP = 5888, BRP = 1792, SEQ = 4096, NSEQ = 128, DSEQ = 8;
 constexpr int ZQ = 0, ZK = 768, ZV = 1536, ZBG = 2304, ZCG = 2816, ZBI = 3328, ZU = 3840, ZGV = 4352, ZGA = 4864, ZGG = 5376, ZGT = 5888;
 constexpr int BR_A = 0, BR_B = 256, BR_C = 768, BR_D = 1280;
 constexpr float EPS = 1e-6f, LOG2E = 1.4426950408889634f, LN2 = 0.6931471805599453f;
@@ -28,7 +28,7 @@
 constexpr size_t MiB = 1u << 20;
 constexpr size_t WS_CTL = 0, CTL_ZERO_BYTES = 1 * MiB;
 constexpr size_t WS_W = 2 * MiB, W_LSTRIDE = 64 * MiB, W_GU1 = 0, W_D1 = 12 * MiB, W_IN = 18 * MiB, W_OUT = 38 * MiB, W_O = 42 * MiB, W_GU2 = 44 * MiB, W_D2 = 56 * MiB;
-constexpr size_t WS_XN = 130 * MiB, WS_ACT = 164 * MiB, WS_F = 258 * MiB, WS_Z = 326 * MiB, WS_OP = 658 * MiB, WS_LSE = 682 * MiB, WS_BR = 683 * MiB,
+constexpr size_t WS_XN = 130 * MiB, WS_ACT = 164 * MiB, WS_F = 258 * MiB, WS_Z = 326 * MiB, WS_GM = 522 * MiB, WS_OP = 658 * MiB, WS_LSE = 682 * MiB, WS_BR = 683 * MiB,
                  WS_MG32 = 743 * MiB, WS_MG = 811 * MiB, WS_END = 845 * MiB;
 constexpr int CW_TMO = 0, CW_BAR = 4096;
 constexpr int LDS_BYTES = 147456, MISC_OFF = LDS_BYTES - 256;
@@ -94,27 +94,45 @@
 };
 struct EpiZ {
     static constexpr bool PERM = true;
-    bf16_t* O; int ldc; int sig_from;
+    bf16_t* O; int ldc; int gate_from; bf16_t* GMb;
     __device__ __forceinline__ void operator()(const f32x4 (&acc)[2][2][4][2], const Unit& u, int wr, int wc, int fr, int fq) const {
-        const int row0 = u.pm * BM + wr * 64 + fr, col0 = u.pn * BM + wc * 32 + 8 * fq;
-        const bool sg = u.pn >= sig_from;
-#pragma unroll
-        for (int ai = 0; ai < 2; ++ai)
-#pragma unroll
-            for (int m = 0; m < 4; ++m)
-#pragma unroll
-                for (int bj = 0; bj < 2; ++bj) {
-                    float o[8];
-#pragma unroll
-                    for (int n = 0; n < 2; ++n)
-#pragma unroll
-                        for (int e = 0; e < 4; ++e) { const float v = acc[ai][bj][m][n][e]; o[4 * n + e] = v; }
-                    if (sg) {
-#pragma unroll
-                        for (int e = 0; e < 8; ++e) o[e] = frcp(1.0f + fexp2(-LOG2E * o[e]));
+        const int row0 = u.pm * BM + wr * 64 + fr;
+        if (u.pn < gate_from) {
+            const int col0 = u.pn * BM + wc * 32 + 8 * fq;
+#pragma unroll
+            for (int ai = 0; ai < 2; ++ai)
+#pragma unroll
+                for (int m = 0; m < 4; ++m)
+#pragma unroll
+                    for (int bj = 0; bj < 2; ++bj) {
+                        float o[8];
+#pragma unroll
+                        for (int n = 0; n < 2; ++n)
+#pragma unroll
+                            for (int e = 0; e < 4; ++e) o[4 * n + e] = acc[ai][bj][m][n][e];
+                        *(u32x4*)(O + (size_t)(row0 + ai * HALF + m * 16) * ldc + col0 + bj * HALF) = pack8(o);
                     }
-                    *(u32x4*)(O + (size_t)(row0 + ai * HALF + m * 16) * ldc + col0 + bj * HALF) = pack8(o);
+        } else {
+            const int col0 = (u.pn - gate_from) * 64 + wc * 16 + 4 * fq;
+#pragma unroll
+            for (int ai = 0; ai < 2; ++ai)
+#pragma unroll
+                for (int m = 0; m < 4; ++m) {
+                    float r1[4], r2[4], r3[4], fin[4];
+#pragma unroll
+                    for (int e = 0; e < 4; ++e) {
+                        const float e0 = fexp2(-LOG2E * fminf(fmaxf(acc[ai][0][m][0][e], -60.f), 60.f)), e1 = fexp2(-LOG2E * fminf(fmaxf(acc[ai][0][m][1][e], -60.f), 60.f));
+                        const float e2 = fexp2(-LOG2E * fminf(fmaxf(acc[ai][1][m][0][e], -60.f), 60.f)), e3 = fexp2(-LOG2E * fminf(fmaxf(acc[ai][1][m][1][e], -60.f), 60.f));
+                        const float s0 = frcp(1.0f + e0), s1 = frcp(1.0f + e1), s2 = frcp(1.0f + e2), s3 = frcp(1.0f + e3);
+                        r1[e] = s0 * (1.0f + e1); r2[e] = s1 * (1.0f + e2); r3[e] = s2 * (1.0f + e3); fin[e] = s3;
+                    }
+                    const size_t off = (size_t)(row0 + ai * HALF + m * 16) * DM + col0;
+                    v2u w; w.x = cvt_pk_bf16(r1[0], r1[1]); w.y = cvt_pk_bf16(r1[2], r1[3]); *(v2u*)(GMb + off) = w;
+                    w.x = cvt_pk_bf16(r2[0], r2[1]); w.y = cvt_pk_bf16(r2[2], r2[3]); *(v2u*)(GMb + (size_t)T * DM + off) = w;
+                    w.x = cvt_pk_bf16(r3[0], r3[1]); w.y = cvt_pk_bf16(r3[2], r3[3]); *(v2u*)(GMb + (size_t)2 * T * DM + off) = w;
+                    w.x = cvt_pk_bf16(fin[0], fin[1]); w.y = cvt_pk_bf16(fin[2], fin[3]); *(v2u*)(GMb + (size_t)3 * T * DM + off) = w;
                 }
+        }
     }
 };
 struct EpiF32 {
@@ -131,32 +149,60 @@
 #pragma unroll
                     for (int n = 0; n < 2; ++n) *(f32x4*)(O + (size_t)(row0 + ai * HALF + m * 16) * ldc + col0 + bj * HALF + n * 16) = acc[ai][bj][m][n];
     }
+    __device__ __forceinline__ void strip(const f32x4 (&sacc)[2], const Unit& u, int wr, int wc, int fr, int fq) const {
+        const size_t r = (size_t)(TP + u.pm * 16 + fr); const int c0 = u.pn * BM + wr * HALF + wc * 32 + 4 * fq;
+#pragma unroll
+        for (int n = 0; n < 2; ++n) *(f32x4*)(O + r * ldc + c0 + n * 16) = sacc[n];
+    }
 };
-template <int MODE> struct EpiGate {
-    static constexpr bool PERM = false;
-    float* S; bf16_t* OB; const bf16_t* sg; int ldg;
+__device__ __forceinline__ void scale8(f32x4& a0, f32x4& a1, const u32x4 g) {
+    a0[0] *= bf_lo(g.x); a0[1] *= bf_hi(g.x); a0[2] *= bf_lo(g.y); a0[3] *= bf_hi(g.y); a1[0] *= bf_lo(g.z); a1[1] *= bf_hi(g.z); a1[2] *= bf_lo(g.w); a1[3] *= bf_hi(g.w);
+}
+struct GateHook {
+    static constexpr bool ACTIVE = true;
+    const bf16_t* GMb;
+    __device__ __forceinline__ bool fires(int t) const { return t == 4 || t == 12 || t == 20; }
+    __device__ __forceinline__ void operator()(int t, f32x4 (&acc)[2][2][4][2], f32x4 (&sacc)[2], const Unit& u, int wr, int wc, int fr, int fq) const {
+        const bf16_t* gm = GMb + (size_t)(t == 4 ? 0 : (t == 12 ? 1 : 2)) * T * DM;
+        const int row0 = u.pm * BM + wr * 64 + fr, col0 = u.pn * BM + wc * 32 + 8 * fq;
+#pragma unroll
+        for (int ai = 0; ai < 2; ++ai)
+#pragma unroll
+            for (int m = 0; m < 4; ++m) {
+#pragma unroll
+                for (int bj = 0; bj < 2; ++bj) scale8(acc[ai][bj][m][0], acc[ai][bj][m][1], *(const u32x4*)(gm + (size_t)(row0 + ai * HALF + m * 16) * DM + col0 + bj * HALF));
+                if (m & 1) asm volatile("" ::: "memory");
+            }
+        scale8(sacc[0], sacc[1], *(const u32x4*)(gm + (size_t)(TP + u.pm * 16 + fr) * DM + u.pn * BM + wr * HALF + wc * 32 + 8 * fq));
+    }
+};
+struct EpiGateFinal {
+    static constexpr bool PERM = true;
+    bf16_t* O; const bf16_t* gm;
     __device__ __forceinline__ void operator()(const f32x4 (&acc)[2][2][4][2], const Unit& u, int wr, int wc, int fr, int fq) const {
-        const int row0 = u.pm * BM + wr * 64 + fr, col0 = u.pn * BM + wc * 32 + 4 * fq;
+        const int row0 = u.pm * BM + wr * 64 + fr, col0 = u.pn * BM + wc * 32 + 8 * fq;
 #pragma unroll
         for (int ai = 0; ai < 2; ++ai)
 #pragma unroll
-            for (int m = 0; m < 4; ++m)
-#pragma unroll
-                for (int bj = 0; bj < 2; ++bj)
-#pragma unroll
-                    for (int n = 0; n < 2; ++n) {
-                        const size_t r = (size_t)(row0 + ai * HALF + m * 16); const int c = col0 + bj * HALF + n * 16;
-                        const v2u gw = *(const v2u*)(sg + r * ldg + c);
-                        f32x4 v = acc[ai][bj][m][n]; v[0] *= bf_lo(gw.x); v[1] *= bf_hi(gw.x); v[2] *= bf_lo(gw.y); v[3] *= bf_hi(gw.y);
-                        if (MODE != 0) v += *(const f32x4*)(S + r * DM + c);
-                        if (MODE != 2) *(f32x4*)(S + r * DM + c) = v;
-                        else { v2u w; w.x = cvt_pk_bf16(v[0], v[1]); w.y = cvt_pk_bf16(v[2], v[3]); *(v2u*)(OB + r * DM + c) = w; }
-                    }
+            for (int m = 0; m < 4; ++m) {
+#pragma unroll
+                for (int bj = 0; bj < 2; ++bj) { const size_t off = (size_t)(row0 + ai * HALF + m * 16) * DM + col0 + bj * HALF;
+                    f32x4 a0 = acc[ai][bj][m][0], a1 = acc[ai][bj][m][1]; scale8(a0, a1, *(const u32x4*)(gm + off));
+                    float o[8] = {a0[0], a0[1], a0[2], a0[3], a1[0], a1[1], a1[2], a1[3]}; *(u32x4*)(O + off) = pack8(o); }
+                if (m & 1) asm volatile("" ::: "memory");
+            }
+    }
+    __device__ __forceinline__ void strip(const f32x4 (&sacc)[2], const Unit& u, int wr, int wc, int fr, int fq) const {
+        const size_t off = (size_t)(TP + u.pm * 16 + fr) * DM + u.pn * BM + wr * HALF + wc * 32 + 8 * fq;
+        f32x4 a0 = sacc[0], a1 = sacc[1]; scale8(a0, a1, *(const u32x4*)(gm + off));
+        float o[8] = {a0[0], a0[1], a0[2], a0[3], a1[0], a1[1], a1[2], a1[3]}; *(u32x4*)(O + off) = pack8(o);
     }
 };
 
-template <class Epi, class Sched, class GemmT>
-__device__ __forceinline__ void gemm_phase(LAS unsigned char* lds, const GemmT g, const Sched& S, const Epi& E, int tid_in) {
+constexpr int STRIP_OFF = 8 * HTB;
+struct NoHook { static constexpr bool ACTIVE = false; __device__ __forceinline__ bool fires(int) const { return false; } template <class... X> __device__ __forceinline__ void operator()(X&&...) const {} };
+template <bool STRIP, class Epi, class Sched, class GemmT, class Hook = NoHook>
+__device__ __forceinline__ void gemm_phase(LAS unsigned char* lds, const GemmT g, const Sched& S, const Epi& E, int tid_in, const Hook& H = Hook()) {
     const int tid = tid_in, wid = __builtin_amdgcn_readfirstlane(tid >> 6), lane = tid & 63, wr = wid >> 2, wc = wid & 3, fr = lane & 15, fq = lane >> 4;
     constexpr int K = GemmT::K, nt = K / BK;
     unsigned voffA[2], voffB[2];
@@ -165,24 +211,37 @@
         voffA[i] = (unsigned)(R * GemmT::lda + C) * 2u; voffB[i] = (unsigned)(Rb * GemmT::ldb + C) * 2u; }
     constexpr size_t kstep = (size_t)(BK * 2);
     constexpr size_t hA = (size_t)HALF * GemmT::lda * 2, hB = (size_t)HALF * GemmT::ldb * 2;
-    constexpr size_t tA = 2 * hA, tB = 2 * hB;
+    constexpr size_t tA = 2 * hA, tB = 2 * hB, tS = (size_t)16 * GemmT::lda * 2;
     const unsigned ldsw = (unsigned)wid * 1024u;
     const int aoff = lds_byte(wr * 64 + fr, fq * 8), boff = lds_byte(wc * 32 + fr, fq * 8);
+    unsigned voffS = 0; int soff = 0;
+    if constexpr (STRIP) { const int p = 16 * wid + (lane & 15), row = p >> 3, c = (p & 7) ^ (row & 7); voffS = (unsigned)(row * GemmT::lda + c * 8) * 2u;
+        soff = STRIP_OFF + (fr * 8 + (fq ^ (fr & 7))) * 16; }
+    const char* const sBase = (const char*)g.A + (size_t)TP * GemmT::lda * 2;
 #define PG8_SA(b, h) (((b) * 2 + (h)) * HTB)
 #define PG8_SB(b, h) ((4 + (b) * 2 + (h)) * HTB)
 #define PG8_STAGE(bufoff, gbase, voff) do { _Pragma("unroll") for (int _i = 0; _i < 2; ++_i) \
         __builtin_amdgcn_global_load_lds((const unsigned*)((const char*)(gbase) + (voff)[_i]), (LAS unsigned*)(lds + (bufoff) + ldsw + _i * 8192), 16, 0, 0); } while (0)
+#define PG8_STAGE_S(b, gbase) do { if constexpr (STRIP) { if (lane < 16) \
+        __builtin_amdgcn_global_load_lds((const unsigned*)((const char*)(gbase) + voffS), (LAS unsigned*)(lds + STRIP_OFF + (b) * 2048 + wid * 256), 16, 0, 0); } } while (0)
 #define PG8_LDA(dst, b, h) do { _Pragma("unroll") for (int m = 0; m < 4; ++m) _Pragma("unroll") for (int k = 0; k < 2; ++k) dst[m][k] = *(const LAS bf16x8*)(lds + PG8_SA(b, h) + aoff + m * 2048 + k * 1024); } while (0)
 #define PG8_LDB(dst, b, h) do { _Pragma("unroll") for (int n = 0; n < 2; ++n) _Pragma("unroll") for (int k = 0; k < 2; ++k) dst[n][k] = *(const LAS bf16x8*)(lds + PG8_SB(b, h) + boff + n * 2048 + k * 1024); } while (0)
+#define PG8_LDS_(b) do { if constexpr (STRIP) { Sf[0] = *(const LAS bf16x8*)(lds + (b) * 2048 + soff); Sf[1] = *(const LAS bf16x8*)(lds + (b) * 2048 + (soff ^ 64)); } } while (0)
 #define PG8_MMA(ai, bj, At, Bt) do { __builtin_amdgcn_s_setprio(1); _Pragma("unroll") for (int m = 0; m < 4; ++m) _Pragma("unroll") for (int n = 0; n < 2; ++n) _Pragma("unroll") for (int k = 0; k < 2; ++k) \
         acc[ai][bj][m][n] = __builtin_amdgcn_mfma_f32_16x16x32_bf16(Bt[n][k], At[m][k], acc[ai][bj][m][n], 0, 0, 0); __builtin_amdgcn_s_setprio(0); } while (0)
+#define PG8_MMA2(m0, m1) do { __builtin_amdgcn_s_setprio(1); _Pragma("unroll") for (int m = m0; m < m1; ++m) _Pragma("unroll") for (int n = 0; n < 2; ++n) _Pragma("unroll") for (int k = 0; k < 2; ++k) { \
+        acc[1][0][m][n] = __builtin_amdgcn_mfma_f32_16x16x32_bf16(B0[n][k], At[m][k], acc[1][0][m][n], 0, 0, 0); acc[1][1][m][n] = __builtin_amdgcn_mfma_f32_16x16x32_bf16(B1[n][k], At[m][k], acc[1][1][m][n], 0, 0, 0); } __builtin_amdgcn_s_setprio(0); } while (0)
+#define PG8_SP2_MMA(b) do { if constexpr (STRIP) { PG8_MMA2(0, 2); PG8_SCHED; PG8_LDS_(b); PG8_SCHED; PG8_MMA2(2, 4); PG8_WAIT_L(0); PG8_MMA_S(); } else { PG8_MMA(1, 0, At, B0); PG8_MMA(1, 1, At, B1); } } while (0)
+#define PG8_MMA_S() do { if constexpr (STRIP) { if (wr == 0) { _Pragma("unroll") for (int n = 0; n < 2; ++n) _Pragma("unroll") for (int k = 0; k < 2; ++k) sacc[n] = __builtin_amdgcn_mfma_f32_16x16x32_bf16(B0[n][k], Sf[k], sacc[n], 0, 0, 0); } \
+        else { _Pragma("unroll") for (int n = 0; n < 2; ++n) _Pragma("unroll") for (int k = 0; k < 2; ++k) sacc[n] = __builtin_amdgcn_mfma_f32_16x16x32_bf16(B1[n][k], Sf[k], sacc[n], 0, 0, 0); } } } while (0)
 #define PG8_WAIT_V(n) asm volatile("s_waitcnt vmcnt(" #n ")" ::: "memory")
+#define PG8_WAIT_VL() do { if constexpr (STRIP) PG8_WAIT_V(9); else PG8_WAIT_V(8); } while (0)
 #define PG8_WAIT_L(n) asm volatile("s_waitcnt lgkmcnt(" #n ")" ::: "memory")
 #define PG8_BAR __builtin_amdgcn_s_barrier()
 #define PG8_SCHED __builtin_amdgcn_sched_barrier(0)
     Unit cur, nxt; int ui = 0;
     if (!S.next(0, cur)) return;
-    f32x4 acc[2][2][4][2];
+    f32x4 acc[2][2][4][2]; f32x4 sacc[2];
 #pragma unroll
     for (int a = 0; a < 2; ++a)
 #pragma unroll
@@ -191,32 +250,38 @@
             for (int m = 0; m < 4; ++m)
 #pragma unroll
                 for (int n = 0; n < 2; ++n) acc[a][b][m][n] = (f32x4){0.f, 0.f, 0.f, 0.f};
-    bf16x8 At[4][2], B0[2][2], B1[2][2];
-    const char* cA = (const char*)g.A + (size_t)cur.pm * tA; const char* cB = (const char*)g.Bt + (size_t)cur.pn * tB;
-    PG8_STAGE(PG8_SB(0, 0), cB, voffB); PG8_STAGE(PG8_SB(0, 1), cB + hB, voffB); PG8_STAGE(PG8_SA(0, 0), cA, voffA); PG8_STAGE(PG8_SA(0, 1), cA + hA, voffA);
+    sacc[0] = (f32x4){0.f, 0.f, 0.f, 0.f}; sacc[1] = (f32x4){0.f, 0.f, 0.f, 0.f};
+    bf16x8 At[4][2], B0[2][2], B1[2][2], Sf[2];
+    const char* cA = (const char*)g.A + (size_t)cur.pm * tA; const char* cB = (const char*)g.Bt + (size_t)cur.pn * tB; const char* cS = sBase + (size_t)cur.pm * tS;
+    PG8_STAGE(PG8_SB(0, 0), cB, voffB); PG8_STAGE(PG8_SB(0, 1), cB + hB, voffB); PG8_STAGE(PG8_SA(0, 0), cA, voffA); PG8_STAGE(PG8_SA(0, 1), cA + hA, voffA); PG8_STAGE_S(0, cS);
     if (wr == 1) PG8_BAR;
-    PG8_WAIT_V(2); PG8_BAR;
+    if constexpr (STRIP) PG8_WAIT_V(3); else PG8_WAIT_V(2);
+    PG8_BAR;
     PG8_STAGE(PG8_SB(1, 0), cB + kstep, voffB); PG8_STAGE(PG8_SA(1, 0), cA + kstep, voffA); PG8_STAGE(PG8_SB(1, 1), cB + hB + kstep, voffB);
     PG8_WAIT_V(6); PG8_BAR;
     for (;;) {
         const bool has_next = S.next(ui + 1, nxt);
         const char* nA = has_next ? (const char*)g.A + (size_t)nxt.pm * tA : cA; const char* nB = has_next ? (const char*)g.Bt + (size_t)nxt.pn * tB : cB;
+        const char* nS = has_next ? sBase + (size_t)nxt.pm * tS : cS;
         for (int t = 0; t < nt; t += 2) {
+            if constexpr (Hook::ACTIVE) { if (H.fires(t)) { int fr2 = fr, fq2 = fq; asm volatile("" : "+v"(fr2), "+v"(fq2)); H(t, acc, sacc, cur, wr, wc, fr2, fq2); } }
             const bool last = (t == nt - 2);
-            const char* a1 = cA + (size_t)(t + 1) * kstep;
-            const char* a2 = last ? nA : cA + (size_t)(t + 2) * kstep; const char* b2 = last ? nB : cB + (size_t)(t + 2) * kstep;
+            const char* a1 = cA + (size_t)(t + 1) * kstep; const char* s1 = cS + (size_t)(t + 1) * kstep;
+            const char* a2 = last ? nA : cA + (size_t)(t + 2) * kstep; const char* b2 = last ? nB : cB + (size_t)(t + 2) * kstep; const char* s2 = last ? nS : cS + (size_t)(t + 2) * kstep;
             const char* a3 = a2 + kstep; const char* b3 = b2 + kstep;
-            PG8_LDB(B0, 0, 0); PG8_LDB(B1, 0, 1); PG8_SCHED; PG8_LDA(At, 0, 0); PG8_STAGE(PG8_SA(1, 1), a1 + hA, voffA);
-            PG8_WAIT_V(8); PG8_WAIT_L(0); PG8_BAR; PG8_MMA(0, 0, At, B0); PG8_MMA(0, 1, At, B1); PG8_BAR; PG8_SCHED;
+            PG8_LDB(B0, 0, 0); PG8_LDB(B1, 0, 1); PG8_SCHED; PG8_LDA(At, 0, 0); PG8_STAGE(PG8_SA(1, 1), a1 + hA, voffA); PG8_STAGE_S(1, s1);
+            PG8_WAIT_VL(); PG8_WAIT_L(0); PG8_BAR; PG8_MMA(0, 0, At, B0); PG8_MMA(0, 1, At, B1); PG8_BAR; PG8_SCHED;
             PG8_LDA(At, 0, 1); PG8_STAGE(PG8_SB(0, 0), b2, voffB); PG8_STAGE(PG8_SB(0, 1), b2 + hB, voffB); PG8_STAGE(PG8_SA(0, 0), a2, voffA);
-            PG8_WAIT_V(8); PG8_WAIT_L(0); PG8_BAR; PG8_MMA(1, 0, At, B0); PG8_MMA(1, 1, At, B1); PG8_BAR; PG8_SCHED;
-            PG8_LDB(B0, 1, 0); PG8_LDB(B1, 1, 1); PG8_SCHED; PG8_LDA(At, 1, 0); PG8_STAGE(PG8_SA(0, 1), a2 + hA, voffA);
-            PG8_WAIT_V(8); PG8_WAIT_L(0); PG8_BAR; PG8_MMA(0, 0, At, B0); PG8_MMA(0, 1, At, B1); PG8_BAR; PG8_SCHED;
+            PG8_WAIT_VL(); PG8_WAIT_L(0); PG8_BAR; PG8_SP2_MMA(0); PG8_BAR; PG8_SCHED;
+            PG8_LDB(B0, 1, 0); PG8_LDB(B1, 1, 1); PG8_SCHED; PG8_LDA(At, 1, 0); PG8_STAGE(PG8_SA(0, 1), a2 + hA, voffA); PG8_STAGE_S(0, s2);
+            PG8_WAIT_VL(); PG8_WAIT_L(0); PG8_BAR; PG8_MMA(0, 0, At, B0); PG8_MMA(0, 1, At, B1); PG8_BAR; PG8_SCHED;
             PG8_LDA(At, 1, 1); PG8_STAGE(PG8_SB(1, 0), b3, voffB); PG8_STAGE(PG8_SB(1, 1), b3 + hB, voffB); PG8_STAGE(PG8_SA(1, 0), a3, voffA);
-            PG8_WAIT_V(8); PG8_WAIT_L(0); PG8_BAR; PG8_MMA(1, 0, At, B0); PG8_MMA(1, 1, At, B1); PG8_BAR; PG8_SCHED;
+            PG8_WAIT_VL(); PG8_WAIT_L(0); PG8_BAR; PG8_SP2_MMA(1); PG8_BAR; PG8_SCHED;
         }
         if (wr == 0) PG8_BAR;
-        E(acc, cur, wr, wc, fr, fq);
+        { int fr2 = fr, fq2 = fq; asm volatile("" : "+v"(fr2), "+v"(fq2));
+          E(acc, cur, wr, wc, fr2, fq2);
+          if constexpr (STRIP) E.strip(sacc, cur, wr, wc, fr2, fq2); }
         if (!has_next) break;
 #pragma unroll
         for (int a = 0; a < 2; ++a)
@@ -226,7 +291,8 @@
                 for (int m = 0; m < 4; ++m)
 #pragma unroll
                     for (int n = 0; n < 2; ++n) acc[a][b][m][n] = (f32x4){0.f, 0.f, 0.f, 0.f};
-        cur = nxt; cA = nA; cB = nB; ++ui;
+        sacc[0] = (f32x4){0.f, 0.f, 0.f, 0.f}; sacc[1] = (f32x4){0.f, 0.f, 0.f, 0.f};
+        cur = nxt; cA = nA; cB = nB; cS = nS; ++ui;
         if (wr == 1) PG8_BAR;
     }
     PG8_WAIT_V(0);
@@ -234,10 +300,16 @@
 #undef PG8_SA
 #undef PG8_SB
 #undef PG8_STAGE
+#undef PG8_STAGE_S
 #undef PG8_LDA
 #undef PG8_LDB
+#undef PG8_LDS_
 #undef PG8_MMA
+#undef PG8_MMA_S
+#undef PG8_MMA2
+#undef PG8_SP2_MMA
 #undef PG8_WAIT_V
+#undef PG8_WAIT_VL
 #undef PG8_WAIT_L
 #undef PG8_BAR
 #undef PG8_SCHED
@@ -320,12 +392,19 @@
     __device__ __forceinline__ bf16* MG() const { return (bf16*)(ws + WS_MG); }
     __device__ __forceinline__ float* Fb() const { return (float*)(ws + WS_F); }
     __device__ __forceinline__ float* LSE() const { return (float*)(ws + WS_LSE); }
-    __device__ __forceinline__ float* MG32() const { return (float*)(ws + WS_MG32); }
+    __device__ __forceinline__ bf16* GM() const { return (bf16*)(ws + WS_GM); }
     __device__ __forceinline__ const float* inp(int i) const { return in[i]; }
 };
 __device__ __forceinline__ bf16* wptr(const Frame& F, int l, size_t off) { return (bf16*)(F.ws + WS_W + (size_t)l * W_LSTRIDE + off); }
 
-__device__ __forceinline__ void tr_item(const float* W, int N, int k0, int n0, bf16* WT, size_t drow0, int ldk, int koff, LAS float* scr, int lane) {
+__device__ __forceinline__ int wt_row(int mode, int s) {
+    if (mode == 1) return (s >> 7) * 256 + (s & 127);
+    if (mode == 2) return (s >> 7) * 256 + 128 + (s & 127);
+    if (mode == 3 && s >= ZGT) { const int i = (s - ZGT) >> 10, j = (s - ZGT) & 1023, q = j >> 6, wc = (j >> 4) & 3, fq = (j >> 2) & 3, e = j & 3;
+        return ZGT + 256 * q + 128 * (i >> 1) + 32 * wc + 8 * fq + 4 * (i & 1) + e; }
+    return s;
+}
+__device__ __forceinline__ void tr_item(const float* W, int N, int k0, int n0, bf16* WT, int mode, int ldk, int koff, LAS float* scr, int lane) {
 #pragma unroll 8
     for (int i = 0; i < 32; ++i) { const int kk = 2 * i + (lane >> 5); scr[kk * 33 + (lane & 31)] = W[(size_t)(k0 + kk) * N + n0 + (lane & 31)]; }
     LDS_WAIT(); asm volatile("" ::: "memory");
@@ -333,7 +412,7 @@
 #pragma unroll
     for (int j = 0; j < 4; ++j) { const int n = (lane >> 3) + 8 * j; const LAS float* s = scr + (8 * c) * 33 + n;
         v4u o; o.x = cvt_pk_bf16(s[0 * 33], s[1 * 33]); o.y = cvt_pk_bf16(s[2 * 33], s[3 * 33]); o.z = cvt_pk_bf16(s[4 * 33], s[5 * 33]); o.w = cvt_pk_bf16(s[6 * 33], s[7 * 33]);
-        *(GAS v4u*)(WT + (drow0 + n) * (size_t)ldk + koff + k0 + 8 * c) = o; }
+        *(GAS v4u*)(WT + (size_t)wt_row(mode, n0 + n) * (size_t)ldk + koff + k0 + 8 * c) = o; }
     LDS_WAIT(); asm volatile("" ::: "memory");
 }
 __device__ __forceinline__ void rms_row_to_bf16(const float* xrow, const float* g, bf16* orow, float* xcopy, int lane) {
@@ -360,7 +439,7 @@
         if (r < 1408) { W = F.inp(I_F1G) + (size_t)l * DM * FF; K = DM; N = FF; ldk = DM; dst = W_GU1; mode = 1; }
         else if ((r -= 1408) < 1408) { W = F.inp(I_F1U) + (size_t)l * DM * FF; K = DM; N = FF; ldk = DM; dst = W_GU1; mode = 2; }
         else if ((r -= 1408) < 1408) { W = F.inp(I_F1D) + (size_t)l * FF * DM; K = FF; N = DM; ldk = FF; dst = W_D1; }
-        else if ((r -= 1408) < 4992) { W = F.inp(I_WIN) + (size_t)l * DM * ZP; K = DM; N = ZP; ldk = DM; dst = W_IN; }
+        else if ((r -= 1408) < 4992) { W = F.inp(I_WIN) + (size_t)l * DM * ZN; K = DM; N = ZN; ldk = DM; dst = W_IN; mode = 3; }
         else if ((r -= 4992) < 128) { W = F.inp(I_WOA) + (size_t)l * 256 * DM; K = 256; N = DM; ldk = BRP; koff = BR_A; dst = W_OUT; }
         else if ((r -= 128) < 256) { W = F.inp(I_WOB) + (size_t)l * 512 * DM; K = 512; N = DM; ldk = BRP; koff = BR_B; dst = W_OUT; }
         else if ((r -= 256) < 256) { W = F.inp(I_WOC) + (size_t)l * 512 * DM; K = 512; N = DM; ldk = BRP; koff = BR_C; dst = W_OUT; }
@@ -371,8 +450,7 @@
         else { r -= 1408; W = F.inp(I_F2D) + (size_t)l * FF * DM; K = FF; N = DM; ldk = FF; dst = W_D2; }
         (void)K;
         const int nblk = N / 32, kb = r / nblk, nb = r % nblk, k0 = 64 * kb, n0 = 32 * nb;
-        const size_t drow0 = mode == 0 ? (size_t)n0 : (size_t)((n0 / 128) * 256 + (n0 % 128) + (mode == 2 ? 128 : 0));
-        tr_item(W, N, k0, n0, wptr(F, l, dst), drow0, ldk, koff, scr, F.lane);
+        tr_item(W, N, k0, n0, wptr(F, l, dst), mode, ldk, koff, scr, F.lane);
     }
     for (int m = gw; m < T; m += NGW) {
         const float* src = m < TP ? F.inp(I_XP) + (size_t)m * DM : F.inp(I_XS) + (size_t)(m - TP) * DM;
@@ -437,15 +515,16 @@
         sc[i] = a;
     }
     const float c1 = 0.125f * LOG2E, c2 = alibi_slope(head) * (float)d * LOG2E;
-    const int kq = 128 + 16 * w + q;
+    const int kq = 128 + 16 * w + q; const int jb0 = jb == 0 ? -1 : 0;
     float mx = -INFINITY;
 #pragma unroll
     for (int i = 0; i < 10; ++i)
 #pragma unroll
         for (int e = 0; e < 4; ++e) {
             const int kap = 16 * (kt0 + i) + 4 * h + e; const int rel = kq - kap;
-            const bool valid = (rel >= 0) && (rel <= 128) && (jb > 0 || kap >= 128);
-            const float v = valid ? sc[i][e] * c1 - c2 * (float)rel : -INFINITY;
+            const int bad = ((rel | (128 - rel)) >> 31) | (jb0 & ((kap - 128) >> 31));
+            const float x = sc[i][e] * c1 - c2 * (float)rel;
+            const float v = __uint_as_float((__float_as_uint(x) & ~(unsigned)bad) | (0xff800000u & (unsigned)bad));
             sc[i][e] = v; mx = fmaxf(mx, v);
         }
     mx = fmaxf(mx, __shfl_xor(mx, 16)); mx = fmaxf(mx, __shfl_xor(mx, 32));
@@ -780,10 +859,10 @@
 template <int K> __device__ __forceinline__ void run_phase(LAS unsigned char* lds, float* out_, unsigned char* ws_, int l) {
     const Frame F = make_frame(lds, out_, ws_);
     if constexpr (K == 0) { p0_prologue(F); }
-    if constexpr (K == 1) { pg8::Gemm<DM, DM, DM> g{F.XN(), wptr(F, l, W_GU1)}; pg8::StaticOrder<T, 2 * FF> S; S.init(F.G, F.bid); pg8::EpiSwiGLU E{F.ACT(), FF}; pg8::gemm_phase(F.lds, g, S, E, F.tid); }
-    if constexpr (K == 2) { pg8::Gemm<FF, FF, FF> g{F.ACT(), wptr(F, l, W_D1)}; pg8::StaticOrder<T, DM> S; S.init(F.G, F.bid); pg8::EpiF32 E{F.Fb(), DM}; pg8::gemm_phase(F.lds, g, S, E, F.tid); }
+    if constexpr (K == 1) { pg8::Gemm<DM, DM, DM> g{F.XN(), wptr(F, l, W_GU1)}; pg8::StaticOrder<T, 2 * FF> S; S.init(F.G, F.bid); pg8::EpiSwiGLU E{F.ACT(), FF}; pg8::gemm_phase<false>(F.lds, g, S, E, F.tid); }
+    if constexpr (K == 2) { pg8::Gemm<FF, FF, FF> g{F.ACT(), wptr(F, l, W_D1)}; pg8::StaticOrder<TP, DM> S; S.init(F.G, F.bid); pg8::EpiF32 E{F.Fb(), DM}; pg8::gemm_phase<true>(F.lds, g, S, E, F.tid); }
     if constexpr (K == 3) { norm_phase(F, F.inp(I_F1POST) + l * DM, 0.5f, F.inp(I_MPRE) + l * DM); }
-    if constexpr (K == 4) { pg8::Gemm<DM, DM, DM> g{F.XN(), wptr(F, l, W_IN)}; pg8::StaticOrder<T, ZP> S; S.init(F.G, F.bid); pg8::EpiZ E{F.Z(), ZP, ZGT / 256}; pg8::gemm_phase(F.lds, g, S, E, F.tid); }
+    if constexpr (K == 4) { pg8::Gemm<DM, DM, DM> g{F.XN(), wptr(F, l, W_IN)}; pg8::StaticOrder<T, ZN> S; S.init(F.G, F.bid); pg8::EpiZ E{F.Z(), ZP, ZGT / 256, F.GM()}; pg8::gemm_phase<false>(F.lds, g, S, E, F.tid); }
     if constexpr (K == 5) {
         attn_sample_phase(F, l);
         { const Frame F2 = make_frame(lds, out_, ws_); for (int u = F2.bid; u < 1536; u += F2.G) attn_prompt_unit(F2, u); }
@@ -794,20 +873,12 @@
         { const Frame F2 = make_frame(lds, out_, ws_); kv_out_phase(F2, l); }
     }
     if constexpr (K == 6) { attn_merge_phase(F); }
-    if constexpr (K == 7) {
-        { pg8::StaticOrder<T, DM> S; S.init(F.G, F.bid); const bf16* wo = wptr(F, l, W_OUT);
-          pg8::Gemm<256, BRP, BRP> g{F.BR() + BR_A, wo + BR_A}; pg8::EpiGate<0> E{F.MG32(), F.MG(), F.Z() + ZGT, ZP}; pg8::gemm_phase(F.lds, g, S, E, F.tid); }
-        { const Frame F2 = make_frame(lds, out_, ws_); pg8::StaticOrder<T, DM> S; S.init(F2.G, F2.bid); const bf16* wo = wptr(F2, l, W_OUT);
-          pg8::Gemm<512, BRP, BRP> g{F2.BR() + BR_B, wo + BR_B}; pg8::EpiGate<1> E{F2.MG32(), F2.MG(), F2.Z() + ZGT + 1024, ZP}; pg8::gemm_phase(F2.lds, g, S, E, F2.tid); }
-        { const Frame F2 = make_frame(lds, out_, ws_); pg8::StaticOrder<T, DM> S; S.init(F2.G, F2.bid); const bf16* wo = wptr(F2, l, W_OUT);
-          pg8::Gemm<512, BRP, BRP> g{F2.BR() + BR_C, wo + BR_C}; pg8::EpiGate<1> E{F2.MG32(), F2.MG(), F2.Z() + ZGT + 2048, ZP}; pg8::gemm_phase(F2.lds, g, S, E, F2.tid); }
-        { const Frame F2 = make_frame(lds, out_, ws_); pg8::StaticOrder<T, DM> S; S.init(F2.G, F2.bid); const bf16* wo = wptr(F2, l, W_OUT);
-          pg8::Gemm<512, BRP, BRP> g{F2.BR() + BR_D, wo + BR_D}; pg8::EpiGate<2> E{F2.MG32(), F2.MG(), F2.Z() + ZGT + 3072, ZP}; pg8::gemm_phase(F2.lds, g, S, E, F2.tid); }
-    }
-    if constexpr (K == 8) { pg8::Gemm<DM, DM, DM> g{F.MG(), wptr(F, l, W_O)}; pg8::StaticOrder<T, DM> S; S.init(F.G, F.bid); pg8::EpiF32 E{F.Fb(), DM}; pg8::gemm_phase(F.lds, g, S, E, F.tid); }
+    if constexpr (K == 7) { pg8::Gemm<BRP, BRP, BRP> g{F.BR(), wptr(F, l, W_OUT)}; pg8::StaticOrder<TP, DM> S; S.init(F.G, F.bid);
+        pg8::EpiGateFinal E{F.MG(), F.GM() + (size_t)3 * T * DM}; pg8::GateHook H{F.GM()}; pg8::gemm_phase<true>(F.lds, g, S, E, F.tid, H); }
+    if constexpr (K == 8) { pg8::Gemm<DM, DM, DM> g{F.MG(), wptr(F, l, W_O)}; pg8::StaticOrder<TP, DM> S; S.init(F.G, F.bid); pg8::EpiF32 E{F.Fb(), DM}; pg8::gemm_phase<true>(F.lds, g, S, E, F.tid); }
     if constexpr (K == 9) { norm_phase(F, F.inp(I_MPOST) + l * DM, 1.0f, F.inp(I_F2PRE) + l * DM); }
-    if constexpr (K == 10) { pg8::Gemm<DM, DM, DM> g{F.XN(), wptr(F, l, W_GU2)}; pg8::StaticOrder<T, 2 * FF> S; S.init(F.G, F.bid); pg8::EpiSwiGLU E{F.ACT(), FF}; pg8::gemm_phase(F.lds, g, S, E, F.tid); }
-    if constexpr (K == 11) { pg8::Gemm<FF, FF, FF> g{F.ACT(), wptr(F, l, W_D2)}; pg8::StaticOrder<T, DM> S; S.init(F.G, F.bid); pg8::EpiF32 E{F.Fb(), DM}; pg8::gemm_phase(F.lds, g, S, E, F.tid); }
+    if constexpr (K == 10) { pg8::Gemm<DM, DM, DM> g{F.XN(), wptr(F, l, W_GU2)}; pg8::StaticOrder<T, 2 * FF> S; S.init(F.G, F.bid); pg8::EpiSwiGLU E{F.ACT(), FF}; pg8::gemm_phase<false>(F.lds, g, S, E, F.tid); }
+    if constexpr (K == 11) { pg8::Gemm<FF, FF, FF> g{F.ACT(), wptr(F, l, W_D2)}; pg8::StaticOrder<TP, DM> S; S.init(F.G, F.bid); pg8::EpiF32 E{F.Fb(), DM}; pg8::gemm_phase<true>(F.lds, g, S, E, F.tid); }
     if constexpr (K == 12) { norm_phase(F, F.inp(I_F2POST) + l * DM, 0.5f, l == 0 ? F.inp(I_F1PRE) + DM : nullptr); }
 }
 #if MK_N_LAUNCHES == 1
```

Result: faster. 3.099 ms (-12.5%).
